# Kernel optimization log

Measured on AMD Instinct MI355X. Metric: run time of the kernel, lower is better.

Reference implementation:

```python
"""Hybrid decoder trunk of DEPTH post-norm (DeepNorm) layers. Each layer is a single mixer
sub-layer with three parallel head groups (Hymba-style) that all read the same adaLN-modulated
residual stream through one combined input projection:
  - RG-LRU (Griffin / Hawk) channel groups after a width-4 causal depthwise convolution
  - native sparse attention (compressed / top-k selected / sliding-window branches, ALiBi)
  - HGRN2 gated linear recurrence with state expansion, chunkwise form
Every group output is multiplied by its own SiLU gate path, the groups are concatenated over
the mixing width and mapped back by one output projection:
  x <- LayerNorm(alpha * x + (1 + gate_c) * W_out(concat(groups)))
Inputs:  x (BATCH, SEQ, D_MODEL) f32, c (BATCH, D_MODEL) f32, per-layer weights stacked on DEPTH.
Output:  (BATCH, SEQ, D_MODEL).
"""
import jax
import jax.numpy as jnp
from jax import lax
import numpy as np

D_MODEL = 4096
BATCH = 4
SEQ = 2048
DEPTH = 2

HEAD_DIM = 128
D_MIX = D_MODEL
D_RG = D_MIX // 4
D_NSA = D_MIX // 2
D_HG = D_MIX - D_RG - D_NSA

RG_BLOCKS = D_RG // HEAD_DIM
RG_CONV = 4
RG_C = 8.0

NSA_HEADS = D_NSA // HEAD_DIM
NSA_KV = 2
NSA_GROUP = NSA_HEADS // NSA_KV
CMP_LEN = 32
CMP_STRIDE = 16
CMP_HIDDEN = 256
SEL_LEN = 64
SEL_TOPN = 16
WINDOW = 512
Q_BLOCK = 64

HG_HEADS = D_HG // HEAD_DIM
HG_CHUNK = 64

ALPHA = (2.0 * DEPTH) ** 0.25
BETA = (8.0 * DEPTH) ** -0.25
ADA_SCALE = 0.1
LN_EPS = 1e-5
RMS_EPS = 1e-6
NEG_INF = -1e30
FORCE_SCORE = 1e9

KV_COLS = 2 * NSA_KV * HEAD_DIM
IN_SIZES = (D_RG, D_RG,
            D_NSA, KV_COLS, KV_COLS, KV_COLS, 3 * NSA_HEADS, D_NSA,
            D_HG, D_HG, D_HG, D_HG)
N_IN = sum(IN_SIZES)


def _layer_norm(x, g, b):
    xf = x.astype(jnp.float32)
    mu = jnp.mean(xf, axis=-1, keepdims=True)
    var = jnp.mean(jnp.square(xf - mu), axis=-1, keepdims=True)
    return ((xf - mu) * lax.rsqrt(var + LN_EPS)).astype(x.dtype) * g + b


def _masked_softmax(logits, valid):
    p = jax.nn.softmax(jnp.where(valid, logits, NEG_INF), axis=-1)
    return p * valid


def _alibi_slopes():
    h = np.arange(1, NSA_HEADS + 1, dtype=np.float32)
    s = np.power(np.float32(2.0), -8.0 * h / NSA_HEADS).astype(np.float32)
    return jnp.asarray(s.reshape(NSA_KV, NSA_GROUP))


def _causal_dwconv(x, w, b):
    T = x.shape[1]
    xp = jnp.pad(x, ((0, 0), (RG_CONV - 1, 0), (0, 0)))
    y = b
    for j in range(RG_CONV):
        y = y + xp[:, j:j + T] * w[j]
    return y


def _rg_lru(x, w_a, b_a, w_x, b_x, lam):
    B, T, _ = x.shape
    xb = x.reshape(B, T, RG_BLOCKS, HEAD_DIM)
    r = jax.nn.sigmoid(jnp.einsum('btnd,nde->btne', xb, w_a).reshape(B, T, D_RG) + b_a)
    i = jax.nn.sigmoid(jnp.einsum('btnd,nde->btne', xb, w_x).reshape(B, T, D_RG) + b_x)
    log_a = (-RG_C * jax.nn.softplus(-lam) * r).astype(jnp.float32)
    a = jnp.exp(log_a)
    mult = jnp.sqrt(-jnp.expm1(2.0 * log_a))
    mult = mult.at[:, 0].set(1.0)
    bx = mult * (i * x).astype(jnp.float32)

    def combine(left, right):
        a_l, b_l = left
        a_r, b_r = right
        return a_l * a_r, a_r * b_l + b_r

    _, h = lax.associative_scan(combine, (a, bx), axis=1)
    return h.astype(x.dtype)


def _nsa(q, kv_c, kv_s, kv_w, gate_logits, pe_k, pe_v, w1_k, w2_k, w1_v, w2_v):
    B, T, _ = q.shape
    dt = q.dtype
    f32 = jnp.float32
    G, R, D = NSA_KV, NSA_GROUP, HEAD_DIM
    scale = D ** -0.5
    slopes = _alibi_slopes()
    qh = q.reshape(B, T, G, R, D)

    def kv_split(kv):
        k, v = jnp.split(kv, 2, axis=-1)
        return k.reshape(B, T, G, D), v.reshape(B, T, G, D)

    kc, vc = kv_split(kv_c)
    ks, vs = kv_split(kv_s)
    kw, vw = kv_split(kv_w)
    t_pos = jnp.arange(T)

    n_cmp = (T - CMP_LEN) // CMP_STRIDE + 1
    cmp_idx = np.arange(n_cmp)[:, None] * CMP_STRIDE + np.arange(CMP_LEN)[None, :]

    def compress(k, pe, w1, w2):
        blk = k[:, cmp_idx] + pe[:, None, :]
        blk = blk.transpose(0, 1, 3, 2, 4).reshape(B, n_cmp, G, CMP_LEN * D)
        return jax.nn.silu(blk @ w1) @ w2

    k_cmp = compress(kc, pe_k, w1_k, w2_k)
    v_cmp = compress(vc, pe_v, w1_v, w2_v)
    cmp_end = jnp.asarray(cmp_idx[:, -1])
    d_cmp = (t_pos[:, None] - cmp_end[None, :]).astype(f32)
    lg_cmp = (jnp.einsum('btgrd,bjgd->bgrtj', qh, k_cmp).astype(f32) * scale
              - slopes[None, :, :, None, None] * d_cmp)
    p_cmp = _masked_softmax(lg_cmp, d_cmp >= 0)
    o_cmp = jnp.einsum('bgrtj,bjgd->btgrd', p_cmp.astype(dt), v_cmp)

    n_sel = T // SEL_LEN
    top_n = min(SEL_TOPN, n_sel)
    s_c = np.arange(n_cmp) * CMP_STRIDE
    s_s = np.arange(n_sel) * SEL_LEN
    overlap = np.clip(np.minimum(s_c[:, None] + CMP_LEN, s_s[None, :] + SEL_LEN)
                      - np.maximum(s_c[:, None], s_s[None, :]), 0, None).astype(np.float32) / CMP_LEN
    imp = jnp.einsum('bgrtj,jn->bgtn', p_cmp, jnp.asarray(overlap))
    n_ids = jnp.arange(n_sel)
    cur = t_pos // SEL_LEN
    future = jnp.asarray(s_s)[None, :] > t_pos[:, None]
    forced = (n_ids[None, :] == 0) | (n_ids[None, :] == cur[:, None]) | (n_ids[None, :] == cur[:, None] - 1)
    imp = jnp.where(future, NEG_INF, jnp.where(forced, FORCE_SCORE, imp))
    _, sel_idx = lax.top_k(imp, top_n)

    n_qb = T // Q_BLOCK
    q_blocks = qh.reshape(B, n_qb, Q_BLOCK, G, R, D).transpose(1, 0, 2, 3, 4, 5)
    idx_blocks = sel_idx.reshape(B, G, n_qb, Q_BLOCK, top_n).transpose(2, 0, 1, 3, 4)
    ks_blk = ks.reshape(B, n_sel, SEL_LEN, G, D).transpose(0, 3, 1, 2, 4)
    vs_blk = vs.reshape(B, n_sel, SEL_LEN, G, D).transpose(0, 3, 1, 2, 4)
    kw_pad = jnp.pad(kw, ((0, 0), (WINDOW, 0), (0, 0), (0, 0)))
    vw_pad = jnp.pad(vw, ((0, 0), (WINDOW, 0), (0, 0), (0, 0)))
    b_ix = jnp.arange(B)[:, None, None, None]
    g_ix = jnp.arange(G)[None, :, None, None]
    n_keys = top_n * SEL_LEN

    def block_fn(args):
        qb, idx, qb_i = args
        q0 = qb_i * Q_BLOCK
        tq = q0 + jnp.arange(Q_BLOCK)
        kg = ks_blk[b_ix, g_ix, idx]
        vg = vs_blk[b_ix, g_ix, idx]
        pos = idx[..., None] * SEL_LEN + jnp.arange(SEL_LEN)
        d_sel = (tq[None, None, :, None, None] - pos).reshape(B, G, 1, Q_BLOCK, n_keys).astype(f32)
        lg = jnp.einsum('bqgrd,bgqnld->bgrqnl', qb, kg).reshape(B, G, R, Q_BLOCK, n_keys).astype(f32) * scale
        p_sel = _masked_softmax(lg - slopes[None, :, :, None, None] * d_sel, d_sel >= 0)
        o_sel = jnp.einsum('bgrqk,bgqkd->bqgrd', p_sel.astype(dt), vg.reshape(B, G, Q_BLOCK, n_keys, D))
        kwin = lax.dynamic_slice_in_dim(kw_pad, q0, WINDOW + Q_BLOCK, axis=1)
        vwin = lax.dynamic_slice_in_dim(vw_pad, q0, WINDOW + Q_BLOCK, axis=1)
        kpos = q0 - WINDOW + jnp.arange(WINDOW + Q_BLOCK)
        d_win = tq[:, None] - kpos[None, :]
        valid = (d_win >= 0) & (d_win < WINDOW) & (kpos[None, :] >= 0)
        lw = (jnp.einsum('bqgrd,bkgd->bgrqk', qb, kwin).astype(f32) * scale
              - slopes[None, :, :, None, None] * d_win.astype(f32))
        p_win = _masked_softmax(lw, valid)
        o_win = jnp.einsum('bgrqk,bkgd->bqgrd', p_win.astype(dt), vwin)
        return o_sel, o_win

    o_sel, o_win = lax.map(block_fn, (q_blocks, idx_blocks, jnp.arange(n_qb)))
    o_sel = o_sel.transpose(1, 0, 2, 3, 4, 5).reshape(B, T, G, R, D)
    o_win = o_win.transpose(1, 0, 2, 3, 4, 5).reshape(B, T, G, R, D)

    g = jax.nn.sigmoid(gate_logits.reshape(B, T, G, R, 3))
    o = g[..., 0:1] * o_cmp + g[..., 1:2] * o_sel + g[..., 2:3] * o_win
    return o.reshape(B, T, D_NSA)


def _hgrn2(q, f_logit, v, out_gate, lb, norm_g):
    B, T, _ = q.shape
    dt = q.dtype
    f32 = jnp.float32
    n_ch = T // HG_CHUNK
    z = f_logit.astype(f32)
    lb = lb.astype(f32)
    log_f = jnp.logaddexp(jnp.log(lb), jnp.log1p(-lb) + jax.nn.log_sigmoid(z))
    k = (1.0 - lb) * jax.nn.sigmoid(-z)
    qs = jax.nn.silu(q.astype(f32))

    def chunks(a):
        return a.reshape(B, n_ch, HG_CHUNK, HG_HEADS, HEAD_DIM).transpose(1, 0, 2, 3, 4)

    qc, kc, vc, lfc = chunks(qs), chunks(k), chunks(v.astype(f32)), chunks(log_f)
    causal = jnp.tril(jnp.ones((HG_CHUNK, HG_CHUNK), dtype=bool))

    def step(S, inp):
        q_, k_, v_, lf = inp
        b = jnp.cumsum(lf, axis=1)
        b_last = b[:, -1]
        o_inter = jnp.einsum('bthk,bhkv->bthv', q_ * jnp.exp(b), S)
        diff = b[:, :, None] - b[:, None, :]
        decay = jnp.exp(jnp.where(causal[None, :, :, None, None], diff, -jnp.inf))
        A = jnp.einsum('bthk,btshk->bhts', q_, decay * k_[:, None])
        o_intra = jnp.einsum('bhts,bshv->bthv', A, v_)
        S = S * jnp.exp(b_last)[..., None] + jnp.einsum('bshk,bshv->bhkv', k_ * jnp.exp(b_last[:, None] - b), v_)
        return S, o_inter + o_intra

    S0 = jnp.zeros((B, HG_HEADS, HEAD_DIM, HEAD_DIM), f32)
    _, o = lax.scan(step, S0, (qc, kc, vc, lfc))
    o = o.transpose(1, 0, 2, 3, 4).reshape(B, T, HG_HEADS, HEAD_DIM)
    o = o * lax.rsqrt(jnp.mean(o * o, axis=-1, keepdims=True) + RMS_EPS) * norm_g.astype(f32)
    return (o.reshape(B, T, D_HG) * jax.nn.silu(out_gate.astype(f32))).astype(dt)


def setup_inputs(seed: int = 0) -> dict:
    key = jax.random.key(seed)
    ks = jax.random.split(key, 24)
    f32 = jnp.float32

    def nrm(k, shape, s):
        return jax.random.normal(k, shape, f32) * s

    a0 = jax.random.uniform(ks[11], (DEPTH, D_RG), f32, 0.9, 0.999) ** (1.0 / RG_C)
    return {
        "x": nrm(ks[0], (BATCH, SEQ, D_MODEL), 1.0),
        "c": nrm(ks[1], (BATCH, D_MODEL), 1.0),
        "w_ada": nrm(ks[2], (DEPTH, D_MODEL, 3 * D_MODEL), ADA_SCALE * D_MODEL ** -0.5),
        "b_ada": nrm(ks[3], (DEPTH, 3 * D_MODEL), 0.02),
        "w_in": nrm(ks[4], (DEPTH, D_MODEL, N_IN), D_MODEL ** -0.5),
        "rg_conv_w": nrm(ks[5], (DEPTH, RG_CONV, D_RG), RG_CONV ** -0.5),
        "rg_conv_b": nrm(ks[6], (DEPTH, D_RG), 0.02),
        "rg_w_a": nrm(ks[7], (DEPTH, RG_BLOCKS, HEAD_DIM, HEAD_DIM), HEAD_DIM ** -0.5),
        "rg_b_a": nrm(ks[8], (DEPTH, D_RG), 0.02),
        "rg_w_x": nrm(ks[9], (DEPTH, RG_BLOCKS, HEAD_DIM, HEAD_DIM), HEAD_DIM ** -0.5),
        "rg_b_x": nrm(ks[10], (DEPTH, D_RG), 0.02),
        "rg_lambda": jnp.log(a0) - jnp.log1p(-a0),
        "nsa_pe_k": nrm(ks[12], (DEPTH, CMP_LEN, HEAD_DIM), 0.1),
        "nsa_pe_v": nrm(ks[13], (DEPTH, CMP_LEN, HEAD_DIM), 0.1),
        "nsa_cmp_w1_k": nrm(ks[14], (DEPTH, CMP_LEN * HEAD_DIM, CMP_HIDDEN), (CMP_LEN * HEAD_DIM) ** -0.5),
        "nsa_cmp_w2_k": nrm(ks[15], (DEPTH, CMP_HIDDEN, HEAD_DIM), CMP_HIDDEN ** -0.5),
        "nsa_cmp_w1_v": nrm(ks[16], (DEPTH, CMP_LEN * HEAD_DIM, CMP_HIDDEN), (CMP_LEN * HEAD_DIM) ** -0.5),
        "nsa_cmp_w2_v": nrm(ks[17], (DEPTH, CMP_HIDDEN, HEAD_DIM), CMP_HIDDEN ** -0.5),
        "hg_lower_bounds": nrm(ks[18], (DEPTH, D_HG), 1.0),
        "hg_norm_g": 1.0 + nrm(ks[19], (DEPTH, HEAD_DIM), 0.02),
        "w_out": nrm(ks[20], (DEPTH, D_MIX, D_MODEL), BETA * D_MIX ** -0.5),
        "ln_g": 1.0 + nrm(ks[21], (DEPTH, D_MODEL), 0.02),
        "ln_b": nrm(ks[22], (DEPTH, D_MODEL), 0.02),
    }


def reference(x, c, w_ada, b_ada, w_in, rg_conv_w, rg_conv_b, rg_w_a, rg_b_a, rg_w_x, rg_b_x,
              rg_lambda, nsa_pe_k, nsa_pe_v, nsa_cmp_w1_k, nsa_cmp_w2_k, nsa_cmp_w1_v, nsa_cmp_w2_v,
              hg_lower_bounds, hg_norm_g, w_out, ln_g, ln_b):
    lbs = jnp.cumsum(jax.nn.softmax(hg_lower_bounds.astype(jnp.float32), axis=0), axis=0)
    lbs = lbs - lbs[0]
    splits = [int(s) for s in np.cumsum(IN_SIZES)[:-1]]
    for l in range(DEPTH):
        mod = c @ w_ada[l] + b_ada[l]
        shift, scale, gate = jnp.split(mod, 3, axis=-1)
        u = x * (1.0 + scale[:, None]) + shift[:, None]
        proj = u @ w_in[l]
        (rg_x, rg_g, nsa_q, kv_c, kv_s, kv_w, nsa_gl, nsa_g,
         hg_q, hg_f, hg_i, hg_g) = jnp.split(proj, splits, axis=-1)
        y_rg = _rg_lru(_causal_dwconv(rg_x, rg_conv_w[l], rg_conv_b[l]),
                       rg_w_a[l], rg_b_a[l], rg_w_x[l], rg_b_x[l], rg_lambda[l]) * jax.nn.silu(rg_g)
        y_nsa = _nsa(nsa_q, kv_c, kv_s, kv_w, nsa_gl, nsa_pe_k[l], nsa_pe_v[l],
                     nsa_cmp_w1_k[l], nsa_cmp_w2_k[l], nsa_cmp_w1_v[l], nsa_cmp_w2_v[l]) * jax.nn.silu(nsa_g)
        y_hg = _hgrn2(hg_q, hg_f, hg_i, hg_g, lbs[l], hg_norm_g[l])
        y = jnp.concatenate([y_rg, y_nsa, y_hg], axis=-1) @ w_out[l]
        x = _layer_norm(ALPHA * x + (1.0 + gate[:, None]) * y, ln_g[l], ln_b[l])
    return x
```

## Files before the change

kernel.hip:

```cpp
#include <hip/hip_runtime.h>
#include <cstdio>
#include <cstdint>
#define MK_SPLIT 0
#define PROBE_DUP -1
namespace pg8 {
#define PG8_LAS __attribute__((address_space(3)))
typedef unsigned short bf16_t;
typedef short bf16x8 __attribute__((ext_vector_type(8)));
typedef float f32x4 __attribute__((ext_vector_type(4)));
typedef unsigned u32x4 __attribute__((ext_vector_type(4)));
constexpr int BM = 256, BK = 64, HALF = 128, HTB = HALF * BK * 2  , STAGE_BYTES = 8 * HTB, NXCD = 8, WGM = 8;

__host__ __device__ __forceinline__ int lds_byte(int r, int c) { const int st = (r >> 4) * 2 + (c >> 5), rr = r & 15, cc = c & 31, ob = rr * 64 + cc * 2; return st * 1024 + (ob ^ (((ob >> 9) & 1) << 5)); }
__host__ __device__ __forceinline__ void stage_rc(int b, int& R, int& C) { const int st = b / 1024, sb = b % 1024, swz = sb ^ (((sb >> 9) & 1) << 5); R = (st >> 1) * 16 + swz / 64; C = (st & 1) * 32 + (swz % 64) / 2; }
__host__ __device__ __forceinline__ int perm32(int rho) { const int n = rho >> 4, i = rho & 15; return 8 * (i >> 2) + 4 * n + (i & 3); }

struct Unit { int pm, pn; };
struct Gemm { const bf16_t* A; const bf16_t* Bt; int M, N, K; };

struct StaticOrder {
    int nM, nN, nwg, G, c;
    __host__ __device__ void init(int M, int N, int G_, int c_) { nM = M / BM; nN = N / BM; nwg = nM * nN; G = G_; c = c_; }
    __host__ __device__ bool next(int i, Unit& u) const {
        const long L = (long)i * G + c; if (L >= nwg) return false;
        int wgid = (int)L; { const int q = nwg / NXCD, r = nwg % NXCD, xcd = wgid % NXCD, off = wgid / NXCD; wgid = (xcd < r ? xcd * (q + 1) : r * (q + 1) + (xcd - r) * q) + off; }
        const int nig = WGM * nN, gid = wgid / nig, fm = gid * WGM, gsz = (nM - fm) < WGM ? (nM - fm) : WGM;
        u.pm = fm + ((wgid % nig) % gsz); u.pn = (wgid % nig) / gsz; return true;
    }
    __device__ __forceinline__ void a_ready(const Unit&) const {}
    __device__ __forceinline__ void done(const Unit&) const {}
};

__device__ __forceinline__ unsigned cvt_pk_bf16(float lo, float hi) { unsigned r; asm volatile("v_cvt_pk_bf16_f32 %0, %1, %2" : "=v"(r) : "v"(lo), "v"(hi)); return r; }
typedef float f32x2 __attribute__((ext_vector_type(2)));

struct EpiBf16 {
    static constexpr bool PERM = true, AFTER_DRAIN = false;
    bf16_t* O; int ldc;
    __device__ __forceinline__ void operator()(const f32x4 (&acc)[2][2][4][2], const Unit& u, int wr, int wc, int fr, int fq) const {
        const int row0 = u.pm * BM + wr * 64 + fr; const int col0 = u.pn * BM + wc * 32 + 8 * fq;
#pragma unroll
        for (int ai = 0; ai < 2; ++ai)
#pragma unroll
            for (int m = 0; m < 4; ++m) { bf16_t* rowp = O + (size_t)(row0 + ai * HALF + m * 16) * ldc + col0;
#pragma unroll
                for (int bj = 0; bj < 2; ++bj) { const f32x4 v0 = acc[ai][bj][m][0], v1 = acc[ai][bj][m][1];
                    u32x4 w; w.x = cvt_pk_bf16(v0[0], v0[1]); w.y = cvt_pk_bf16(v0[2], v0[3]); w.z = cvt_pk_bf16(v1[0], v1[1]); w.w = cvt_pk_bf16(v1[2], v1[3]);
                    *(u32x4*)(rowp + bj * HALF) = w; } }
    }
};
struct EpiResid {
    static constexpr bool PERM = false, AFTER_DRAIN = false;
    const float* xres; float* V; const float* gate; int gate_stride; int rows_per_batch; int ldc; float alpha;
    __device__ __forceinline__ void operator()(const f32x4 (&acc)[2][2][4][2], const Unit& u, int wr, int wc, int fr, int fq) const {
        const int bidx = (u.pm * BM) / rows_per_batch; const int col0 = u.pn * BM + wc * 32 + 4 * fq;
        f32x4 gv[2][2];
#pragma unroll
        for (int bj = 0; bj < 2; ++bj)
#pragma unroll
            for (int n = 0; n < 2; ++n) gv[bj][n] = *(const f32x4*)(gate + (size_t)bidx * gate_stride + col0 + bj * HALF + n * 16) + 1.0f;
#pragma unroll
        for (int ai = 0; ai < 2; ++ai)
#pragma unroll
            for (int m = 0; m < 4; ++m) { const size_t off = (size_t)(u.pm * BM + ai * HALF + wr * 64 + m * 16 + fr) * ldc + col0;
#pragma unroll
                for (int bj = 0; bj < 2; ++bj)
#pragma unroll
                    for (int n = 0; n < 2; ++n) { const f32x4 xr = *(const f32x4*)(xres + off + bj * HALF + n * 16);
                        *(f32x4*)(V + off + bj * HALF + n * 16) = xr * alpha + gv[bj][n] * acc[ai][bj][m][n]; } }
    }
};
template <class Epi, class Sched, bool ALIGN_EPI = false, bool SP2 = false>
__device__ __forceinline__ void gemm_phase(PG8_LAS unsigned char* lds, const Gemm g, const Sched& S, const Epi& E) {
    int tid_ = threadIdx.x; asm volatile("" : "+v"(tid_));
    const int tid = tid_, wid = __builtin_amdgcn_readfirstlane(tid >> 6), lane = tid & 63, wr = wid >> 2, wc = wid & 3, fr = lane & 15, fq = lane >> 4;
    const int K = g.K, nt = K / BK;
    unsigned voffA[2], voffB[2];
#pragma unroll
    for (int i = 0; i < 2; ++i) { int R, C; stage_rc(tid * 16 + i * 8192, R, C); const int Rb = Epi::PERM ? ((R & ~31) + perm32(R & 31)) : R;
        voffA[i] = (unsigned)(R * K + C) * 2u; voffB[i] = (unsigned)(Rb * K + C) * 2u; }
    const size_t kstep = (size_t)(BK * 2);
    const size_t hstep = (size_t)HALF * K * 2;
    const size_t tstep = 2 * hstep;
    const unsigned ldsw = (unsigned)wid * 1024u;
    const int aoff = lds_byte(wr * 64 + fr, fq * 8), boff = lds_byte(wc * 32 + fr, fq * 8);
#define PG8_SA(b, h) (((b) * 2 + (h)) * HTB)
#define PG8_SB(b, h) ((4 + (b) * 2 + (h)) * HTB)
#define PG8_STAGE(bufoff, gbase, voff) do { _Pragma("unroll") for (int _i = 0; _i < 2; ++_i) \
        __builtin_amdgcn_global_load_lds((const unsigned*)((const char*)(gbase) + (voff)[_i]), (PG8_LAS unsigned*)(lds + (bufoff) + ldsw + _i * 8192), 16, 0, 0); } while (0)
#define PG8_LDA(dst, b, h) do { _Pragma("unroll") for (int m = 0; m < 4; ++m) _Pragma("unroll") for (int k = 0; k < 2; ++k) dst[m][k] = *(const PG8_LAS bf16x8*)(lds + PG8_SA(b, h) + aoff + m * 2048 + k * 1024); } while (0)
#define PG8_LDB(dst, b, h) do { _Pragma("unroll") for (int n = 0; n < 2; ++n) _Pragma("unroll") for (int k = 0; k < 2; ++k) dst[n][k] = *(const PG8_LAS bf16x8*)(lds + PG8_SB(b, h) + boff + n * 2048 + k * 1024); } while (0)
#define PG8_MMA(ai, bj, At, Bt) do { __builtin_amdgcn_s_setprio(1); _Pragma("unroll") for (int m = 0; m < 4; ++m) _Pragma("unroll") for (int n = 0; n < 2; ++n) _Pragma("unroll") for (int k = 0; k < 2; ++k) \
        acc[ai][bj][m][n] = __builtin_amdgcn_mfma_f32_16x16x32_bf16(Bt[n][k], At[m][k], acc[ai][bj][m][n], 0, 0, 0); __builtin_amdgcn_s_setprio(0); } while (0)
#define PG8_WAIT_V(n) asm volatile("s_waitcnt vmcnt(" #n ")" ::: "memory")
#define PG8_WAIT_L(n) asm volatile("s_waitcnt lgkmcnt(" #n ")" ::: "memory")
#define PG8_BAR __builtin_amdgcn_s_barrier()
#define PG8_SCHED __builtin_amdgcn_sched_barrier(0)
    Unit cur, nxt; int ui = 0;
    if (!S.next(0, cur)) return;
    f32x4 acc[2][2][4][2];
#pragma unroll
    for (int a = 0; a < 2; ++a)
#pragma unroll
        for (int b = 0; b < 2; ++b)
#pragma unroll
            for (int m = 0; m < 4; ++m)
#pragma unroll
                for (int n = 0; n < 2; ++n) acc[a][b][m][n] = (f32x4){0.f, 0.f, 0.f, 0.f};
    bf16x8 At[4][2], B0[2][2], B1[2][2];
    const char* cA = (const char*)g.A + (size_t)cur.pm * tstep; const char* cB = (const char*)g.Bt + (size_t)cur.pn * tstep;
    S.a_ready(cur);
    if constexpr (SP2) {
        PG8_STAGE(PG8_SB(0, 0), cB, voffB); PG8_STAGE(PG8_SB(0, 1), cB + hstep, voffB); PG8_STAGE(PG8_SA(0, 0), cA, voffA); PG8_STAGE(PG8_SA(0, 1), cA + hstep, voffA);
        if (wr == 1) PG8_BAR;
        PG8_WAIT_V(2); PG8_BAR;
        PG8_STAGE(PG8_SB(1, 0), cB + kstep, voffB); PG8_STAGE(PG8_SA(1, 0), cA + kstep, voffA); PG8_STAGE(PG8_SB(1, 1), cB + hstep + kstep, voffB);
        PG8_WAIT_V(6); PG8_BAR;
    } else {
        PG8_STAGE(PG8_SB(0, 0), cB, voffB); PG8_STAGE(PG8_SA(0, 0), cA, voffA); PG8_STAGE(PG8_SB(0, 1), cB + hstep, voffB); PG8_STAGE(PG8_SA(0, 1), cA + hstep, voffA);
        if (wr == 1) PG8_BAR;
        PG8_WAIT_V(4); PG8_BAR;
        PG8_STAGE(PG8_SB(1, 0), cB + kstep, voffB); PG8_STAGE(PG8_SA(1, 0), cA + kstep, voffA); PG8_STAGE(PG8_SB(1, 1), cB + hstep + kstep, voffB);
        PG8_WAIT_V(6); PG8_BAR;
    }
    for (;;) {
        const bool has_next = S.next(ui + 1, nxt);
        const char* nA = has_next ? (const char*)g.A + (size_t)nxt.pm * tstep : cA; const char* nB = has_next ? (const char*)g.Bt + (size_t)nxt.pn * tstep : cB;
        for (int t = 0; t < nt; t += 2) {
            const bool last = (t == nt - 2);
            const char* a1 = cA + (size_t)(t + 1) * kstep;
            const char* a2 = last ? nA : cA + (size_t)(t + 2) * kstep; const char* b2 = last ? nB : cB + (size_t)(t + 2) * kstep;
            const char* a3 = a2 + kstep; const char* b3 = b2 + kstep;
            if (last && has_next) S.a_ready(nxt);
            if constexpr (SP2) {
            PG8_LDB(B0, 0, 0); PG8_LDB(B1, 0, 1); PG8_SCHED; PG8_LDA(At, 0, 0); PG8_STAGE(PG8_SA(1, 1), a1 + hstep, voffA);
            PG8_WAIT_V(8); PG8_WAIT_L(0); PG8_BAR; PG8_MMA(0, 0, At, B0); PG8_MMA(0, 1, At, B1); PG8_BAR; PG8_SCHED;
            PG8_LDA(At, 0, 1); PG8_STAGE(PG8_SB(0, 0), b2, voffB); PG8_STAGE(PG8_SB(0, 1), b2 + hstep, voffB); PG8_STAGE(PG8_SA(0, 0), a2, voffA);
            PG8_WAIT_V(8); PG8_WAIT_L(0); PG8_BAR; PG8_MMA(1, 0, At, B0); PG8_MMA(1, 1, At, B1); PG8_BAR; PG8_SCHED;
            PG8_LDB(B0, 1, 0); PG8_LDB(B1, 1, 1); PG8_SCHED; PG8_LDA(At, 1, 0); PG8_STAGE(PG8_SA(0, 1), a2 + hstep, voffA);
            PG8_WAIT_V(8); PG8_WAIT_L(0); PG8_BAR; PG8_MMA(0, 0, At, B0); PG8_MMA(0, 1, At, B1); PG8_BAR; PG8_SCHED;
            PG8_LDA(At, 1, 1); PG8_STAGE(PG8_SB(1, 0), b3, voffB); PG8_STAGE(PG8_SB(1, 1), b3 + hstep, voffB); PG8_STAGE(PG8_SA(1, 0), a3, voffA);
            PG8_WAIT_V(8); PG8_WAIT_L(0); PG8_BAR; PG8_MMA(1, 0, At, B0); PG8_MMA(1, 1, At, B1); PG8_BAR; PG8_SCHED;
            } else {
            PG8_LDB(B0, 0, 0); PG8_SCHED; PG8_LDA(At, 0, 0); PG8_STAGE(PG8_SA(1, 1), a1 + hstep, voffA);
            PG8_WAIT_L(8); PG8_BAR; PG8_WAIT_L(0); PG8_MMA(0, 0, At, B0); PG8_BAR; PG8_SCHED;
            PG8_LDB(B1, 0, 1); PG8_STAGE(PG8_SB(0, 0), b2, voffB);
            PG8_BAR; PG8_WAIT_L(0); PG8_MMA(0, 1, At, B1); PG8_BAR;
            PG8_LDA(At, 0, 1); PG8_STAGE(PG8_SA(0, 0), a2, voffA);
            PG8_BAR; PG8_WAIT_L(0); PG8_MMA(1, 0, At, B0); PG8_BAR; PG8_SCHED;
            PG8_STAGE(PG8_SB(0, 1), b2 + hstep, voffB);
            PG8_WAIT_V(6); PG8_BAR; PG8_MMA(1, 1, At, B1); PG8_BAR;
            PG8_LDB(B0, 1, 0); PG8_SCHED; PG8_LDA(At, 1, 0); PG8_STAGE(PG8_SA(0, 1), a2 + hstep, voffA);
            PG8_WAIT_L(8); PG8_BAR; PG8_WAIT_L(0); PG8_MMA(0, 0, At, B0); PG8_BAR; PG8_SCHED;
            PG8_LDB(B1, 1, 1); PG8_STAGE(PG8_SB(1, 0), b3, voffB);
            PG8_BAR; PG8_WAIT_L(0); PG8_MMA(0, 1, At, B1); PG8_BAR;
            PG8_LDA(At, 1, 1); PG8_STAGE(PG8_SA(1, 0), a3, voffA);
            PG8_BAR; PG8_WAIT_L(0); PG8_MMA(1, 0, At, B0); PG8_BAR; PG8_SCHED;
            PG8_STAGE(PG8_SB(1, 1), b3 + hstep, voffB);
            PG8_WAIT_V(6); PG8_BAR; PG8_MMA(1, 1, At, B1); PG8_BAR;
            }
        }
        if constexpr (ALIGN_EPI) { if (wr == 0) PG8_BAR; }
        if constexpr (!Epi::AFTER_DRAIN) { E(acc, cur, wr, wc, fr, fq); S.done(cur); }
        if (!has_next) break;
#pragma unroll
        for (int a = 0; a < 2; ++a)
#pragma unroll
            for (int b = 0; b < 2; ++b)
#pragma unroll
                for (int m = 0; m < 4; ++m)
#pragma unroll
                    for (int n = 0; n < 2; ++n) acc[a][b][m][n] = (f32x4){0.f, 0.f, 0.f, 0.f};
        cur = nxt; cA = nA; cB = nB; ++ui;
        if constexpr (ALIGN_EPI) { if (wr == 1) PG8_BAR; }
    }
    PG8_WAIT_V(0);
    if constexpr (!ALIGN_EPI) { if (wr == 0) PG8_BAR; }
    PG8_BAR;
    if constexpr (Epi::AFTER_DRAIN) { E.fused(acc, cur, wr, wc, fr, fq, lds, wid, lane); S.done(cur); }
#undef PG8_SA
#undef PG8_SB
#undef PG8_STAGE
#undef PG8_LDA
#undef PG8_LDB
#undef PG8_MMA
#undef PG8_WAIT_V
#undef PG8_WAIT_L
#undef PG8_BAR
#undef PG8_SCHED
}
}

constexpr int DM = 4096, BATCH = 4, SEQ = 2048, DEPTH = 2, MROWS = BATCH * SEQ;
constexpr int HD = 128, D_RG = 1024, D_NSA = 2048, D_HG = 1024;
constexpr int NIN = 11824, NPAD = 12032;
constexpr int NHEADS = 16, NKV = 2, NGRP = 8;
constexpr int NCMP = 127, NSEL = 32, TOPN = 16, WINDOW = 512;
constexpr int PC_RGX = 0, PC_RGG = 1024, PC_Q = 2048, PC_KVC = 4096, PC_KVS = 4608, PC_KVW = 5120, PC_NSAG = 5632,
              PC_HGQ = 7680, PC_HGF = 8704, PC_HGI = 9728, PC_HGG = 10752, PC_GL = 11776;
constexpr float LN_EPS = 1e-5f, RMS_EPS = 1e-6f, ALPHA = 1.41421356237309515f;
constexpr float SM_SCALE = 0.088388347648318440f;
constexpr float LOG2E = 1.4426950408889634f;

constexpr size_t MiB = 1u << 20;
constexpr size_t WS_CTL = 0, CTL_ZERO_BYTES = 1 * MiB;
constexpr size_t WS_WIN  = 2 * MiB;
constexpr size_t WS_WOUT = 190 * MiB;
constexpr size_t WS_W1T  = 254 * MiB;
constexpr size_t WS_W2T  = 262 * MiB;
constexpr size_t WS_RGW  = 263 * MiB;
constexpr size_t WS_MOD  = 264 * MiB;
constexpr size_t WS_U    = 266 * MiB;
constexpr size_t WS_P    = 330 * MiB;
constexpr size_t WS_XRES = 518 * MiB;
constexpr size_t WS_V    = 646 * MiB;
constexpr size_t WS_YCAT = 774 * MiB;
constexpr size_t WS_OACC = 838 * MiB;
constexpr size_t WS_HS   = 902 * MiB;
constexpr size_t WS_HDEC = 966 * MiB;
constexpr size_t WS_RGSA = 967 * MiB;
constexpr size_t WS_RGSH = 967 * MiB + 512 * 1024;
constexpr size_t WS_RGC  = 968 * MiB;
constexpr size_t WS_KCMP = 969 * MiB;
constexpr size_t WS_VCMP = 969 * MiB + 256 * 1024;
constexpr size_t WS_SEL  = 970 * MiB;
constexpr size_t WS_END  = 972 * MiB;

constexpr int CW_TMO = 0;
constexpr int CW_BAR = 4096;
constexpr int CW_Q = 8192;

constexpr int RING_BYTES = 131072;
constexpr int LDSCTL_OFF = 143360, MISC_OFF = LDSCTL_OFF + 320;
constexpr int LDS_BYTES = 147456;
constexpr int NWAVES = 8;

#define GAS __attribute__((address_space(1)))
#define LAS __attribute__((address_space(3)))
typedef unsigned short bf16;
typedef unsigned v4u __attribute__((ext_vector_type(4)));
typedef unsigned v2u __attribute__((ext_vector_type(2)));
typedef float f32x4 __attribute__((ext_vector_type(4)));
typedef float f32x16 __attribute__((ext_vector_type(16)));
typedef short bf16x8 __attribute__((ext_vector_type(8)));
typedef short s16x4 __attribute__((ext_vector_type(4)));
typedef GAS unsigned gu32;
#define RLX_AGENT __ATOMIC_RELAXED, __HIP_MEMORY_SCOPE_AGENT
#define LDS_WAIT() asm volatile("s_waitcnt lgkmcnt(0)" ::: "memory")
#define VM_WAIT() asm volatile("s_waitcnt vmcnt(0)" ::: "memory")
#define SBAR() __builtin_amdgcn_sched_barrier(0)
__device__ __forceinline__ unsigned f2bf(float f) { unsigned u = __builtin_bit_cast(unsigned, f); return (u + 0x7fffu + ((u >> 16) & 1u)) >> 16; }
__device__ __forceinline__ unsigned pk2(float lo, float hi) { return f2bf(lo) | (f2bf(hi) << 16); }
__device__ __forceinline__ float bf2f(unsigned h) { return __builtin_bit_cast(float, h << 16); }
__device__ __forceinline__ float bflo(unsigned w) { return __builtin_bit_cast(float, w << 16); }
__device__ __forceinline__ float bfhi(unsigned w) { return __builtin_bit_cast(float, w & 0xffff0000u); }
__device__ __forceinline__ float sigm(float x) { return 1.0f / (1.0f + __expf(-x)); }
__device__ __forceinline__ float silu(float x) { return x / (1.0f + __expf(-x)); }
__device__ __forceinline__ int crow(int r, int hi) { return (r & 3) + 8 * (r >> 2) + 4 * hi; }
__device__ __forceinline__ unsigned cvtpk(float lo, float hi) { unsigned r; asm volatile("v_cvt_pk_bf16_f32 %0, %1, %2" : "=v"(r) : "v"(lo), "v"(hi)); return r; }
__device__ __forceinline__ float wave_sum(float v) {
#pragma unroll
    for (int o = 1; o < 64; o <<= 1) v += __shfl_xor(v, o);
    return v;
}
#define XB_TMO      128
#define XB_XCNT(j)  (256  + 64 * (j))
#define XB_XSUB(j)  (1280 + 64 * (j))
#define XB_XGEN(j)  (2304 + 64 * (j))
#define XB_TOP      3328
#define XB_TOPGEN   3392
#define XCD_BAR_WORDS 3456
#define XB_SPIN_CAP (1u << 18)

__device__ __forceinline__ unsigned xb_ld(unsigned* p)              { return __hip_atomic_load(p, __ATOMIC_RELAXED, __HIP_MEMORY_SCOPE_AGENT); }
__device__ __forceinline__ unsigned xb_add(unsigned* p, unsigned v) { return __hip_atomic_fetch_add(p, v, __ATOMIC_RELAXED, __HIP_MEMORY_SCOPE_AGENT); }
__device__ __forceinline__ unsigned xb_xcc_id() { return (unsigned)__builtin_amdgcn_s_getreg((3 << 11) | 20) & 0xFu; }
#define XB_SPIN(cond, bar) do { unsigned _sp = 0; while (cond) { __builtin_amdgcn_s_sleep(1); \
    if ((++_sp & 255u) == 0u) { if (xb_ld(&(bar)[XB_TMO])) break; if (_sp > XB_SPIN_CAP) { atomicAdd(&(bar)[XB_TMO], 1u); break; } } } } while (0)

struct XcdBarrier {
    unsigned* bar; unsigned x;
    volatile LAS unsigned* st;
};

__device__ __forceinline__ XcdBarrier xcd_barrier_post(unsigned* bar, volatile LAS unsigned* st) {
    XcdBarrier b; b.bar = bar; b.x = xb_xcc_id(); b.st = st;
    if (threadIdx.x == 0) (void)xb_add(&bar[XB_XCNT(b.x)], 1u);
    return b;
}
__device__ __forceinline__ void xcd_barrier_complete(unsigned* bar, unsigned x, unsigned& nloc, unsigned& nx) {
    const unsigned G = gridDim.x * gridDim.y * gridDim.z;
    unsigned sum, cnt, mine, sp = 0u;
    for (;;) {
        sum = 0u; cnt = 0u; mine = 0u;
#pragma unroll 1
        for (unsigned j = 0; j < 16; ++j) { const unsigned c = xb_ld(&bar[XB_XCNT(j)]); sum += c; cnt += (c > 0u) ? 1u : 0u; mine = (j == x) ? c : mine; }
        if (sum == G) break;
        __builtin_amdgcn_s_sleep(1);
        if ((++sp & 255u) == 0u) { if (xb_ld(&bar[XB_TMO])) break; if (sp > XB_SPIN_CAP) { atomicAdd(&bar[XB_TMO], 1u); break; } }
    }
    nloc = mine > 0u ? mine : 1u; nx = cnt > 0u ? cnt : 1u;
}

__device__ __forceinline__ void xcd_barrier(const XcdBarrier& b) {
    asm volatile("s_waitcnt vmcnt(0)" ::: "memory");
    __syncthreads();
    if (threadIdx.x == 0) {
        unsigned* bar = b.bar;
        __builtin_amdgcn_s_waitcnt(0);
        unsigned nloc = b.st[0], nx = b.st[1];
        if (nloc == 0u) { xcd_barrier_complete(bar, b.x, nloc, nx); b.st[0] = nloc; b.st[1] = nx; }
        const unsigned old = xb_add(&bar[XB_XSUB(b.x)], 1u);
        const unsigned gen = old / nloc;
        if (old + 1u == (gen + 1u) * nloc) {
            __builtin_amdgcn_fence(__ATOMIC_RELEASE, "agent");
            asm volatile("s_waitcnt vmcnt(0)" ::: "memory");
            const unsigned og = xb_add(&bar[XB_TOP], 1u);
            const unsigned tg = og / nx;
            if (og + 1u == (tg + 1u) * nx) xb_add(&bar[XB_TOPGEN], 1u);
            else XB_SPIN(xb_ld(&bar[XB_TOPGEN]) == tg, bar);
            __builtin_amdgcn_fence(__ATOMIC_ACQUIRE, "agent");
            xb_add(&bar[XB_XGEN(b.x)], 1u);
            asm volatile("s_waitcnt vmcnt(0)" ::: "memory");
        } else {
            XB_SPIN(xb_ld(&bar[XB_XGEN(b.x)]) == gen, bar);
            __builtin_amdgcn_fence(__ATOMIC_ACQUIRE, "agent");
            asm volatile("s_waitcnt vmcnt(0)" ::: "memory");
        }
    }
    __syncthreads();
}

struct Frame {
    LAS unsigned char* lds;
    volatile LAS unsigned* MISC;
    gu32* ctl;
    int tid, lane, wave, vcu, G;
    unsigned char* ws; float* out;
    const float* const* in;
};
__device__ __forceinline__ bf16* ws_bf(const Frame& F, size_t off) { return (bf16*)(F.ws + off); }
__device__ __forceinline__ float* ws_f(const Frame& F, size_t off) { return (float*)(F.ws + off); }

__device__ __forceinline__ int launder_u(int v) { asm volatile("" : "+v"(v)); return __builtin_amdgcn_readfirstlane(v); }
template <class T> __device__ __forceinline__ T* launder_p(T* p) { const unsigned long long a = (unsigned long long)p;
    const unsigned lo = (unsigned)launder_u((int)(unsigned)a), hi = (unsigned)launder_u((int)(unsigned)(a >> 32)); return (T*)(((unsigned long long)hi << 32) | lo); }
__device__ __forceinline__ void launder(Frame& F) {
    F.ws = launder_p(F.ws); F.out = launder_p(F.out); F.ctl = (gu32*)launder_p((unsigned*)F.ctl);
    F.G = launder_u(F.G); F.vcu = launder_u(F.vcu);
    { const unsigned lb = (unsigned)launder_u((int)(unsigned)(uintptr_t)F.lds); F.lds = (LAS unsigned char*)(uintptr_t)lb; F.MISC = (volatile LAS unsigned*)(F.lds + MISC_OFF); }
    { int t = threadIdx.x; asm volatile("" : "+v"(t)); F.tid = t; F.lane = t & 63; F.wave = __builtin_amdgcn_readfirstlane(t >> 6); }
}

__device__ __forceinline__ int q_next(Frame& F, int qid) {
    __syncthreads();
    if (F.tid == 0) F.MISC[0] = __hip_atomic_fetch_add(F.ctl + CW_Q + 64 * qid, 1u, RLX_AGENT);
    __syncthreads();
    return (int)F.MISC[0];
}

__device__ __forceinline__ int win_src_col(int np) { return np < 5632 ? np : (np < 11776 ? np + 48 : (np < 11824 ? np - 11776 + 5632 : -1)); }
template <int MODE>
__device__ __forceinline__ void transpose_item(const float* W, int K, int N, bf16* WT, LAS float* scr, int kb, int nb, int lane) {
    const int k0 = 64 * kb, n0 = 64 * nb, rr = lane >> 4, cq = lane & 15;
    int nsrc = n0 + 4 * cq; if (MODE == 1) nsrc = win_src_col(nsrc);
    const float* src = W + (size_t)(k0 + rr) * N + (nsrc >= 0 ? nsrc : 0);
    f32x4 v[16];
#pragma unroll
    for (int i = 0; i < 16; ++i) v[i] = (nsrc >= 0) ? *(const GAS f32x4*)(src + (size_t)(4 * i) * N) : (f32x4){0.f, 0.f, 0.f, 0.f};
#pragma unroll
    for (int i = 0; i < 16; ++i) { LAS float* d = scr + (4 * i + rr) * 65 + 4 * cq; d[0] = v[i][0]; d[1] = v[i][1]; d[2] = v[i][2]; d[3] = v[i][3]; }
    LDS_WAIT(); asm volatile("" ::: "memory");
    const int c = lane & 7;
#pragma unroll
    for (int j = 0; j < 8; ++j) { const int n = (lane >> 3) + 8 * j; const LAS float* s = scr + (8 * c) * 65 + n;
        v4u o; o.x = pk2(s[0 * 65], s[1 * 65]); o.y = pk2(s[2 * 65], s[3 * 65]); o.z = pk2(s[4 * 65], s[5 * 65]); o.w = pk2(s[6 * 65], s[7 * 65]);
        *(GAS v4u*)(WT + (size_t)(n0 + n) * K + k0 + 8 * c) = o; }
    LDS_WAIT(); asm volatile("" ::: "memory");
}

__device__ __forceinline__ void ada_item(Frame& F, int item) {
    const int l = item / 384, n0 = (item % 384) * 32;
    const float* W = F.in[2] + (size_t)l * DM * 12288;
    const LAS float* cl = (const LAS float*)F.lds;
    LAS float* red = (LAS float*)(F.lds + 65536);
    const int kq = F.lane >> 3, nq = F.lane & 7;
    f32x4 acc[4];
#pragma unroll
    for (int b = 0; b < 4; ++b) acc[b] = (f32x4){0.f, 0.f, 0.f, 0.f};
#pragma unroll 8
    for (int i = 0; i < 64; ++i) {
        const int k = 64 * i + 8 * F.wave + kq;
        const f32x4 w = *(const GAS f32x4*)(W + (size_t)k * 12288 + n0 + 4 * nq);
#pragma unroll
        for (int b = 0; b < 4; ++b) acc[b] += w * cl[b * DM + k];
    }
#pragma unroll
    for (int b = 0; b < 4; ++b)
#pragma unroll
        for (int e = 0; e < 4; ++e) { float v = acc[b][e]; v += __shfl_xor(v, 8); v += __shfl_xor(v, 16); v += __shfl_xor(v, 32);
            if (kq == 0) red[(F.wave * 4 + b) * 32 + 4 * nq + e] = v; }
    __syncthreads();
    if (F.tid < 128) { const int b = F.tid >> 5, n = F.tid & 31; float s = 0.f;
#pragma unroll
        for (int w = 0; w < 8; ++w) s += red[(w * 4 + b) * 32 + n];
        ws_f(F, WS_MOD)[(size_t)(l * 4 + b) * 12288 + n0 + n] = s + F.in[3][l * 12288 + n0 + n]; }
    __syncthreads();
}

__device__ __forceinline__ void p0_prologue(Frame& F) {
    { LAS float* cl = (LAS float*)F.lds;
      for (int i = F.tid; i < 4 * DM / 4; i += NWAVES * 64) ((LAS f32x4*)cl)[i] = ((const GAS f32x4*)F.in[1])[i];
      __syncthreads();
      for (int it = F.vcu; it < 768; it += F.G) ada_item(F, it);
      __syncthreads(); }
    LAS float* scr = (LAS float*)(F.lds + F.wave * 16640);
    const int gw = F.vcu * NWAVES + F.wave, NGW = F.G * NWAVES;
    constexpr int I_WIN = 64 * (NPAD / 64), I_WOUT = 64 * (DM / 64), I_W1 = 64 * 4, I_W2 = 4 * 2, I_RG = 2 * 2;
    constexpr int NIT = 2 * I_WIN + 2 * I_WOUT + 4 * I_W1 + 4 * I_W2 + 32 * I_RG;
    for (int it = gw; it < NIT; it += NGW) {
        int r = it;
        if (r < 2 * I_WIN) { const int l = r / I_WIN; r -= l * I_WIN; const int nblk = NPAD / 64;
            transpose_item<1>(F.in[4] + (size_t)l * DM * NIN, DM, NIN, ws_bf(F, WS_WIN) + (size_t)l * NPAD * DM, scr, r / nblk, r % nblk, F.lane); continue; }
        r -= 2 * I_WIN;
        if (r < 2 * I_WOUT) { const int l = r / I_WOUT; r -= l * I_WOUT; const int nblk = DM / 64;
            transpose_item<0>(F.in[20] + (size_t)l * DM * DM, DM, DM, ws_bf(F, WS_WOUT) + (size_t)l * DM * DM, scr, r / nblk, r % nblk, F.lane); continue; }
        r -= 2 * I_WOUT;
        if (r < 4 * I_W1) { const int lk = r / I_W1; r -= lk * I_W1; const int l = lk >> 1, kv = lk & 1;
            transpose_item<0>((kv ? F.in[16] : F.in[14]) + (size_t)l * 4096 * 256, 4096, 256, ws_bf(F, WS_W1T) + (size_t)lk * 256 * 4096, scr, r / 4, r % 4, F.lane); continue; }
        r -= 4 * I_W1;
        if (r < 4 * I_W2) { const int lk = r / I_W2; r -= lk * I_W2; const int l = lk >> 1, kv = lk & 1;
            transpose_item<0>((kv ? F.in[17] : F.in[15]) + (size_t)l * 256 * 128, 256, 128, ws_bf(F, WS_W2T) + (size_t)lk * 128 * 256, scr, r / 2, r % 2, F.lane); continue; }
        r -= 4 * I_W2;
        { const int mi = r / I_RG; r -= mi * I_RG; const int l = mi >> 4, gate = (mi >> 3) & 1, n = mi & 7;
            transpose_item<0>((gate ? F.in[9] : F.in[7]) + (size_t)(l * 8 + n) * 128 * 128, 128, 128, ws_bf(F, WS_RGW) + (size_t)mi * 128 * 128, scr, r / 2, r % 2, F.lane); }
    }
    { const int g = F.vcu * NWAVES * 64 + F.tid;
      if (g < 2 * 8 * 128 / 2) { const int kv = g >> 9, rest = g & 511, bg = rest >> 6, e = rest & 63;
          ((unsigned*)(F.ws + (kv ? WS_VCMP : WS_KCMP)))[(size_t)(bg * 128 + 127) * 64 + e] = 0u; } }
}

__device__ __forceinline__ void p1_u0(Frame& F) {
    const int gw = F.vcu * NWAVES + F.wave, NGW = F.G * NWAVES;
    const float* mod = ws_f(F, WS_MOD);
    bf16* U = ws_bf(F, WS_U);
    for (int m = gw; m < MROWS; m += NGW) {
        const int b = m / SEQ;
        const GAS f32x4* xr = (const GAS f32x4*)(F.in[0] + (size_t)m * DM);
        const GAS f32x4* sh = (const GAS f32x4*)(mod + (size_t)b * 12288);
        const GAS f32x4* sc = (const GAS f32x4*)(mod + (size_t)b * 12288 + DM);
        GAS v2u* o = (GAS v2u*)(U + (size_t)m * DM);
#pragma unroll 4
        for (int j = 0; j < 16; ++j) { const int idx = 64 * j + F.lane; const f32x4 v = xr[idx] * (sc[idx] + 1.0f) + sh[idx];
            v2u w; w.x = pk2(v[0], v[1]); w.y = pk2(v[2], v[3]); o[idx] = w; }
    }
}

__device__ __forceinline__ void ln_phase(Frame& F, int l, float* xout, bool unext) {
    const int gw = F.vcu * NWAVES + F.wave, NGW = F.G * NWAVES;
    const float* Vb = ws_f(F, WS_V);
    const float* mod = ws_f(F, WS_MOD) + (size_t)(l + 1) * 4 * 12288;
    bf16* U = ws_bf(F, WS_U);
    const GAS f32x4* g4 = (const GAS f32x4*)(F.in[21] + (size_t)l * DM);
    const GAS f32x4* b4 = (const GAS f32x4*)(F.in[22] + (size_t)l * DM);
    for (int m = gw; m < MROWS; m += NGW) {
        const int b = m / SEQ;
        const GAS f32x4* vr = (const GAS f32x4*)(Vb + (size_t)m * DM);
        f32x4 v[16]; float s = 0.f;
#pragma unroll
        for (int j = 0; j < 16; ++j) { v[j] = vr[64 * j + F.lane]; s += (v[j][0] + v[j][1]) + (v[j][2] + v[j][3]); }
        const float mean = wave_sum(s) * (1.0f / DM); float s2 = 0.f;
#pragma unroll
        for (int j = 0; j < 16; ++j) { v[j] = v[j] - mean; s2 += (v[j][0] * v[j][0] + v[j][1] * v[j][1]) + (v[j][2] * v[j][2] + v[j][3] * v[j][3]); }
        const float rstd = 1.0f / sqrtf(wave_sum(s2) * (1.0f / DM) + LN_EPS);
        GAS f32x4* xo = (GAS f32x4*)(xout + (size_t)m * DM);
        if (unext) {
            const GAS f32x4* sh = (const GAS f32x4*)(mod + (size_t)b * 12288);
            const GAS f32x4* sc = (const GAS f32x4*)(mod + (size_t)b * 12288 + DM);
            GAS v2u* o = (GAS v2u*)(U + (size_t)m * DM);
#pragma unroll
            for (int j = 0; j < 16; ++j) { const int idx = 64 * j + F.lane; const f32x4 y = v[j] * rstd * g4[idx] + b4[idx]; xo[idx] = y;
                const f32x4 u = y * (sc[idx] + 1.0f) + sh[idx]; v2u w; w.x = pk2(u[0], u[1]); w.y = pk2(u[2], u[3]); o[idx] = w; }
        } else {
#pragma unroll
            for (int j = 0; j < 16; ++j) { const int idx = 64 * j + F.lane; xo[idx] = v[j] * rstd * g4[idx] + b4[idx]; }
        }
    }
}

__device__ __forceinline__ f32x16 mfma32(bf16x8 a, bf16x8 b, f32x16 c) { return __builtin_amdgcn_mfma_f32_32x32x16_bf16(a, b, c, 0, 0, 0); }
__device__ __forceinline__ f32x4 mfma16(bf16x8 a, bf16x8 b, f32x4 c) { return __builtin_amdgcn_mfma_f32_16x16x32_bf16(a, b, c, 0, 0, 0); }
__device__ __forceinline__ bf16x8 as_bf16x8(v4u w) { return __builtin_bit_cast(bf16x8, w); }

template <int PASS>
__device__ __forceinline__ void rg_item(Frame& F, int l, int item) {
    const int n = item & 7, c = (item >> 3) & 31, b = item >> 8;
    LAS float* xcf = (LAS float*)(F.lds);
    LAS bf16*  xcb = (LAS bf16*)(F.lds + 32768);
    LAS float* aL  = (LAS float*)(F.lds + 50176);
    LAS float* bxL = (LAS float*)(F.lds + 82944);
    LAS float* qs  = (LAS float*)(F.lds + 115712);
    const bf16* P = ws_bf(F, WS_P);
    const int d = F.tid & 127, tq = F.tid >> 7, ch = n * 128 + d;
    const size_t rowbase = (size_t)b * SEQ + 64 * c;
    {
        const float w0 = F.in[5][(l * 4 + 0) * 1024 + ch], w1 = F.in[5][(l * 4 + 1) * 1024 + ch], w2 = F.in[5][(l * 4 + 2) * 1024 + ch],
                    w3 = F.in[5][(l * 4 + 3) * 1024 + ch], cb = F.in[6][l * 1024 + ch];
        float xv[19];
#pragma unroll
        for (int i = 0; i < 19; ++i) { const int tl = 64 * c + 16 * tq - 3 + i; xv[i] = (tl >= 0) ? bf2f(P[((size_t)b * SEQ + tl) * NPAD + PC_RGX + ch]) : 0.f; }
#pragma unroll
        for (int i = 0; i < 16; ++i) { const float y = cb + w0 * xv[i] + w1 * xv[i + 1] + w2 * xv[i + 2] + w3 * xv[i + 3]; const int t = 16 * tq + i;
            xcf[t * 128 + d] = y; xcb[t * 136 + d] = (bf16)f2bf(y); }
    }
    __syncthreads();
    {
        const int rt = F.wave & 1, ct = F.wave >> 1, r32 = F.lane & 31, hi = F.lane >> 5;
        const bf16* WA = ws_bf(F, WS_RGW) + (size_t)((l * 2 + 0) * 8 + n) * 16384;
        const bf16* WX = ws_bf(F, WS_RGW) + (size_t)((l * 2 + 1) * 8 + n) * 16384;
        f32x16 ga = {}, gx = {};
#pragma unroll
        for (int s = 0; s < 8; ++s) {
            const bf16x8 a = *(const LAS bf16x8*)(xcb + (32 * rt + r32) * 136 + 16 * s + 8 * hi);
            const bf16x8 wa = *(const GAS bf16x8*)(WA + (32 * ct + r32) * 128 + 16 * s + 8 * hi);
            const bf16x8 wx = *(const GAS bf16x8*)(WX + (32 * ct + r32) * 128 + 16 * s + 8 * hi);
            ga = mfma32(a, wa, ga); gx = mfma32(a, wx, gx);
        }
        const int e = 32 * ct + r32, che = n * 128 + e;
        const float ba_ = F.in[8][l * 1024 + che], bx_ = F.in[10][l * 1024 + che], lam = F.in[11][l * 1024 + che];
        const float sp8 = 8.0f * log1pf(__expf(-lam));
#pragma unroll
        for (int r = 0; r < 16; ++r) { const int t = 32 * rt + crow(r, hi);
            const float rg = sigm(ga[r] + ba_), ig = sigm(gx[r] + bx_);
            const float la = -sp8 * rg; const float a = __expf(la); float mult = sqrtf(-expm1f(2.0f * la)); if (c == 0 && t == 0) mult = 1.0f;
            aL[t * 128 + e] = a; bxL[t * 128 + e] = mult * ig * xcf[t * 128 + e]; }
    }
    __syncthreads();
    {
        float av[16], bv[16];
#pragma unroll
        for (int i = 0; i < 16; ++i) { av[i] = aL[(16 * tq + i) * 128 + d]; bv[i] = bxL[(16 * tq + i) * 128 + d]; }
        float Ap = 1.0f, H = 0.f;
#pragma unroll
        for (int i = 0; i < 16; ++i) { H = av[i] * H + bv[i]; Ap *= av[i]; }
        qs[(tq * 128 + d) * 2 + 0] = Ap; qs[(tq * 128 + d) * 2 + 1] = H;
        __syncthreads();
        float hin = 0.f, atot = 1.0f;
        if (PASS == 3) hin = ws_f(F, WS_RGC)[(size_t)(b * 32 + c) * 1024 + ch];
        for (int q = 0; q < tq; ++q) { const float aq = qs[(q * 128 + d) * 2], hq = qs[(q * 128 + d) * 2 + 1]; hin = aq * hin + hq; atot *= aq; }
        if (PASS == 1) {
            if (tq == 3) { ws_f(F, WS_RGSA)[(size_t)(b * 32 + c) * 1024 + ch] = atot * Ap; ws_f(F, WS_RGSH)[(size_t)(b * 32 + c) * 1024 + ch] = Ap * hin + H; }
        } else {
            bf16* Y = ws_bf(F, WS_YCAT);
            float h = hin;
#pragma unroll
            for (int i = 0; i < 16; ++i) { h = av[i] * h + bv[i]; const size_t row = rowbase + 16 * tq + i;
                const float gt = bf2f(P[row * NPAD + PC_RGG + ch]);
                Y[row * DM + ch] = (bf16)f2bf(h * silu(gt)); }
        }
    }
    __syncthreads();
}
__device__ __forceinline__ void rg_pass2(Frame& F) {
    const int g = F.vcu * NWAVES * 64 + F.tid;
    if (g < BATCH * D_RG) { const int b = g >> 10, ch = g & 1023; float h = 0.f;
        const float* A = ws_f(F, WS_RGSA); const float* Hh = ws_f(F, WS_RGSH); float* C = ws_f(F, WS_RGC);
#pragma unroll 8
        for (int c = 0; c < 32; ++c) { const size_t idx = (size_t)(b * 32 + c) * 1024 + ch; C[idx] = h; h = A[idx] * h + Hh[idx]; } }
}

__device__ __forceinline__ float hg_lower_bound(const Frame& F, int l, int ch) {
    if (l == 0) return 0.f;
    return 1.0f / (1.0f + __expf(F.in[18][ch] - F.in[18][1024 + ch]));
}
__device__ __forceinline__ void hg_fk(float z, float lb, int l, float& lf, float& kk) {
    if (l == 0) { lf = fminf(z, 0.f) - log1pf(__expf(-fabsf(z))); kk = sigm(-z); }
    else { const float sg = sigm(z); lf = __logf(lb + (1.0f - lb) * sg); kk = (1.0f - lb) * sigm(-z); }
}
__device__ __forceinline__ void hg1_item(Frame& F, int l, int item) {
    const int c = item & 31, bh = item >> 5, b = bh >> 3, h = bh & 7;
    LAS float* part = (LAS float*)(F.lds);
    LAS bf16* kdT = (LAS bf16*)(F.lds + 2048);
    LAS bf16* vT  = (LAS bf16*)(F.lds + 2048 + 18432);
    const bf16* P = ws_bf(F, WS_P);
    const int k = F.tid & 127, tq = F.tid >> 7, ch = h * 128 + k;
    const size_t row0 = (size_t)b * SEQ + 64 * c + 16 * tq;
    const float lb = hg_lower_bound(F, l, ch);
    float lf[16], kk[16]; float ps = 0.f;
#pragma unroll
    for (int i = 0; i < 16; ++i) { const float z = bf2f(P[(row0 + i) * NPAD + PC_HGF + ch]); hg_fk(z, lb, l, lf[i], kk[i]); ps += lf[i]; }
    part[tq * 128 + k] = ps;
    unsigned vv[8];
#pragma unroll
    for (int i = 0; i < 8; ++i) { const unsigned lo = P[(row0 + 2 * i) * NPAD + PC_HGI + ch], hi2 = P[(row0 + 2 * i + 1) * NPAD + PC_HGI + ch]; vv[i] = lo | (hi2 << 16); }
    *(LAS v4u*)(vT + k * 72 + 16 * tq) = (v4u){vv[0], vv[1], vv[2], vv[3]};
    *(LAS v4u*)(vT + k * 72 + 16 * tq + 8) = (v4u){vv[4], vv[5], vv[6], vv[7]};
    __syncthreads();
    {
        float off = 0.f, tot = 0.f;
#pragma unroll
        for (int q = 0; q < 4; ++q) { const float pq = part[q * 128 + k]; tot += pq; if (q < tq) off += pq; }
        float run = off; unsigned w[8];
#pragma unroll
        for (int i = 0; i < 8; ++i) { run += lf[2 * i]; const float k0 = kk[2 * i] * __expf(tot - run); run += lf[2 * i + 1]; const float k1 = kk[2 * i + 1] * __expf(tot - run); w[i] = pk2(k0, k1); }
        *(LAS v4u*)(kdT + k * 72 + 16 * tq) = (v4u){w[0], w[1], w[2], w[3]};
        *(LAS v4u*)(kdT + k * 72 + 16 * tq + 8) = (v4u){w[4], w[5], w[6], w[7]};
        if (tq == 0) ws_f(F, WS_HDEC)[(size_t)item * 128 + k] = __expf(tot);
    }
    __syncthreads();
    {
        const int vt = F.wave >> 1, kt0 = 2 * (F.wave & 1), r32 = F.lane & 31, hi = F.lane >> 5;
        f32x16 a0 = {}, a1 = {};
#pragma unroll
        for (int s = 0; s < 4; ++s) {
            const bf16x8 a = *(const LAS bf16x8*)(vT + (32 * vt + r32) * 72 + 16 * s + 8 * hi);
            const bf16x8 b0 = *(const LAS bf16x8*)(kdT + (32 * kt0 + r32) * 72 + 16 * s + 8 * hi);
            const bf16x8 b1 = *(const LAS bf16x8*)(kdT + (32 * (kt0 + 1) + r32) * 72 + 16 * s + 8 * hi);
            a0 = mfma32(a, b0, a0); a1 = mfma32(a, b1, a1);
        }
        float* HS = ws_f(F, WS_HS) + (size_t)item * 16384;
#pragma unroll
        for (int r = 0; r < 16; ++r) { const int v = 32 * vt + crow(r, hi); HS[v * 128 + 32 * kt0 + r32] = a0[r]; HS[v * 128 + 32 * kt0 + 32 + r32] = a1[r]; }
    }
    __syncthreads();
}
__device__ __forceinline__ void hg_pass2(Frame& F) {
    float* HS = ws_f(F, WS_HS); const float* DEC = ws_f(F, WS_HDEC);
    for (int g = F.vcu * NWAVES * 64 + F.tid; g < 32 * 4096; g += F.G * NWAVES * 64) {
        const int bh = g >> 12, e4 = g & 4095, k4 = (e4 & 31) * 4;
        f32x4 S = {0.f, 0.f, 0.f, 0.f};
#pragma unroll 8
        for (int c = 0; c < 32; ++c) { GAS f32x4* p = (GAS f32x4*)(HS + ((size_t)(bh * 32 + c) * 16384) + e4 * 4);
            const f32x4 tmp = *p; const f32x4 d4 = *(const GAS f32x4*)(DEC + (size_t)(bh * 32 + c) * 128 + k4); *p = S; S = S * d4 + tmp; }
    }
}
__device__ __forceinline__ void hg3_item(Frame& F, int l, int item) {
    const int c = item & 31, bh = item >> 5, b = bh >> 3, h = bh & 7;
    LAS float* part = (LAS float*)(F.lds);
    LAS bf16* qi   = (LAS bf16*)(F.lds + 2048);
    LAS bf16* qd1  = (LAS bf16*)(F.lds + 19456);
    LAS bf16* kd00 = (LAS bf16*)(F.lds + 28160);
    LAS bf16* kd10 = (LAS bf16*)(F.lds + 36864);
    LAS bf16* kd11 = (LAS bf16*)(F.lds + 45568);
    LAS bf16* sT   = (LAS bf16*)(F.lds + 54272);
    LAS bf16* vT   = (LAS bf16*)(F.lds + 89088);
    LAS bf16* Abf  = (LAS bf16*)(F.lds + 107520);
    LAS float* ssq = (LAS float*)(F.lds + 116736);
    const bf16* P = ws_bf(F, WS_P);
    const int k = F.tid & 127, tq = F.tid >> 7, ch = h * 128 + k;
    const size_t row0 = (size_t)b * SEQ + 64 * c + 16 * tq;
    const float lb = hg_lower_bound(F, l, ch);
    float lf[16], kk[16], qv[16]; float ps = 0.f;
#pragma unroll
    for (int i = 0; i < 16; ++i) { const float z = bf2f(P[(row0 + i) * NPAD + PC_HGF + ch]); hg_fk(z, lb, l, lf[i], kk[i]); ps += lf[i];
        qv[i] = silu(bf2f(P[(row0 + i) * NPAD + PC_HGQ + ch])); }
    part[tq * 128 + k] = ps;
    {
        unsigned vv[8];
#pragma unroll
        for (int i = 0; i < 8; ++i) { const unsigned lo = P[(row0 + 2 * i) * NPAD + PC_HGI + ch], hi2 = P[(row0 + 2 * i + 1) * NPAD + PC_HGI + ch]; vv[i] = lo | (hi2 << 16); }
        *(LAS v4u*)(vT + k * 72 + 16 * tq) = (v4u){vv[0], vv[1], vv[2], vv[3]};
        *(LAS v4u*)(vT + k * 72 + 16 * tq + 8) = (v4u){vv[4], vv[5], vv[6], vv[7]};
    }
    {
        const int v = F.tid >> 2, k0 = (F.tid & 3) * 32;
        const GAS f32x4* src = (const GAS f32x4*)(ws_f(F, WS_HS) + (size_t)item * 16384 + v * 128 + k0);
#pragma unroll
        for (int j = 0; j < 4; ++j) { const f32x4 x0 = src[2 * j], x1 = src[2 * j + 1];
            *(LAS v4u*)(sT + v * 136 + k0 + 8 * j) = (v4u){pk2(x0[0], x0[1]), pk2(x0[2], x0[3]), pk2(x1[0], x1[1]), pk2(x1[2], x1[3])}; }
    }
    __syncthreads();
    {
        float off = 0.f;
#pragma unroll
        for (int q = 0; q < 4; ++q) { const float pq = part[q * 128 + k]; if (q < tq) off += pq; }
        const float bref1 = part[k] + part[128 + k];
        float run = off;
#pragma unroll
        for (int i = 0; i < 16; ++i) { run += lf[i]; const int t = 16 * tq + i;
            qi[t * 136 + k] = (bf16)f2bf(qv[i] * __expf(run));
            if (tq < 2) { kd00[t * 136 + k] = (bf16)f2bf(kk[i] * __expf(-run)); kd10[t * 136 + k] = (bf16)f2bf(kk[i] * __expf(bref1 - run)); }
            else { qd1[(t - 32) * 136 + k] = (bf16)f2bf(qv[i] * __expf(run - bref1)); kd11[(t - 32) * 136 + k] = (bf16)f2bf(kk[i] * __expf(bref1 - run)); } }
    }
    __syncthreads();
    const int r32 = F.lane & 31, hi = F.lane >> 5;
    if (F.wave < 4) {
        const int I = (F.wave == 0 || F.wave == 3) ? 0 : 1, J = (F.wave == 2 || F.wave == 3) ? 1 : 0;
        f32x16 a = {};
        if (F.wave != 3) {
            const LAS bf16* Aop = (F.wave == 0) ? qi : qd1;
            const LAS bf16* Bop = (F.wave == 0) ? kd00 : (F.wave == 1 ? kd10 : kd11);
#pragma unroll
            for (int s = 0; s < 8; ++s) a = mfma32(*(const LAS bf16x8*)(Aop + r32 * 136 + 16 * s + 8 * hi), *(const LAS bf16x8*)(Bop + r32 * 136 + 16 * s + 8 * hi), a);
        }
#pragma unroll
        for (int r = 0; r < 16; ++r) { const int tt = crow(r, hi); float x = a[r]; if (I == J && r32 > tt) x = 0.f;
            Abf[(32 * I + tt) * 72 + 32 * J + r32] = (bf16)f2bf(x); }
    }
    __syncthreads();
    {
        const int I = F.wave & 1, vt = F.wave >> 1;
        f32x16 o = {};
#pragma unroll
        for (int s = 0; s < 8; ++s) o = mfma32(*(const LAS bf16x8*)(qi + (32 * I + r32) * 136 + 16 * s + 8 * hi), *(const LAS bf16x8*)(sT + (32 * vt + r32) * 136 + 16 * s + 8 * hi), o);
#pragma unroll
        for (int s = 0; s < 4; ++s) if (s < 2 * (I + 1)) o = mfma32(*(const LAS bf16x8*)(Abf + (32 * I + r32) * 72 + 16 * s + 8 * hi), *(const LAS bf16x8*)(vT + (32 * vt + r32) * 72 + 16 * s + 8 * hi), o);
#pragma unroll
        for (int r = 0; r < 16; ++r) { float ss = o[r] * o[r];
            ss += __shfl_xor(ss, 1); ss += __shfl_xor(ss, 2); ss += __shfl_xor(ss, 4); ss += __shfl_xor(ss, 8); ss += __shfl_xor(ss, 16);
            if (r32 == 0) ssq[(32 * I + crow(r, hi)) * 4 + vt] = ss; }
        __syncthreads();
        const int v = 32 * vt + r32; const float ng = F.in[19][l * 128 + v];
        bf16* Y = ws_bf(F, WS_YCAT);
#pragma unroll
        for (int r = 0; r < 16; ++r) { const int t = 32 * I + crow(r, hi);
            const float tot = (ssq[t * 4] + ssq[t * 4 + 1]) + (ssq[t * 4 + 2] + ssq[t * 4 + 3]);
            const float rs = 1.0f / sqrtf(tot * (1.0f / 128.0f) + RMS_EPS);
            const size_t row = (size_t)b * SEQ + 64 * c + t;
            const float gt = silu(bf2f(P[row * NPAD + PC_HGG + h * 128 + v]));
            Y[row * DM + 3072 + h * 128 + v] = (bf16)f2bf(o[r] * rs * ng * gt); }
    }
    __syncthreads();
}

__device__ __forceinline__ void cmp_item(Frame& F, int l, int item) {
    const int kv = item >> 6, rt = item & 63;
    const int arow = F.lane & 15, kq = F.lane >> 4;
    LAS float* slots = (LAS float*)F.lds;
    LAS bf16* hbf = (LAS bf16*)(F.lds + 65536);
    const bf16* P = ws_bf(F, WS_P);
    int rho = rt * 16 + arow; if (rho > 1015) rho = 1015;
    const int b = rho / 254, rem = rho - b * 254, j = rem >> 1, g = rem & 1;
    const bf16* xrow = P + ((size_t)b * SEQ + 16 * j) * NPAD + PC_KVC + kv * 256 + g * 128;
    const bf16* W1T = ws_bf(F, WS_W1T) + (size_t)(l * 2 + kv) * 256 * 4096;
    const float* pe = (kv ? F.in[13] : F.in[12]) + l * 32 * 128;
    f32x4 acc[16];
#pragma unroll
    for (int n = 0; n < 16; ++n) acc[n] = (f32x4){0.f, 0.f, 0.f, 0.f};
    for (int li = 0; li < 4; ++li) { const int lidx = 4 * F.wave + li;
#pragma unroll
        for (int ds = 0; ds < 4; ++ds) { const int d = 32 * ds + 8 * kq;
            const v4u xa = *(const GAS v4u*)(xrow + (size_t)lidx * NPAD + d);
            const f32x4 p0 = *(const GAS f32x4*)(pe + lidx * 128 + d), p1 = *(const GAS f32x4*)(pe + lidx * 128 + d + 4);
            v4u aw; aw.x = pk2(bflo(xa.x) + p0[0], bfhi(xa.x) + p0[1]); aw.y = pk2(bflo(xa.y) + p0[2], bfhi(xa.y) + p0[3]);
            aw.z = pk2(bflo(xa.z) + p1[0], bfhi(xa.z) + p1[1]); aw.w = pk2(bflo(xa.w) + p1[2], bfhi(xa.w) + p1[3]);
            const bf16x8 a = as_bf16x8(aw); const int kbase = lidx * 128 + d;
#pragma unroll
            for (int n = 0; n < 16; ++n) { const bf16x8 bb = *(const GAS bf16x8*)(W1T + (size_t)(16 * n + arow) * 4096 + kbase); acc[n] = mfma16(a, bb, acc[n]); }
        } }
    if (F.wave >= 4) {
#pragma unroll
        for (int n = 0; n < 16; ++n)
#pragma unroll
            for (int rg = 0; rg < 4; ++rg) slots[((F.wave - 4) * 16 + 4 * kq + rg) * 256 + 16 * n + arow] = acc[n][rg]; }
    __syncthreads();
    if (F.wave < 4) {
#pragma unroll
        for (int n = 0; n < 16; ++n)
#pragma unroll
            for (int rg = 0; rg < 4; ++rg) slots[(F.wave * 16 + 4 * kq + rg) * 256 + 16 * n + arow] += acc[n][rg]; }
    __syncthreads();
#pragma unroll
    for (int e = 0; e < 8; ++e) { const int idx = F.tid * 8 + e; const float s = (slots[idx] + slots[4096 + idx]) + (slots[8192 + idx] + slots[12288 + idx]);
        hbf[(idx >> 8) * 264 + (idx & 255)] = (bf16)f2bf(silu(s)); }
    __syncthreads();
    {
        const bf16* W2T = ws_bf(F, WS_W2T) + (size_t)(l * 2 + kv) * 128 * 256;
        f32x4 a2 = {0.f, 0.f, 0.f, 0.f};
#pragma unroll
        for (int ks = 0; ks < 8; ++ks) { const bf16x8 a = *(const LAS bf16x8*)(hbf + arow * 264 + 32 * ks + 8 * kq);
            const bf16x8 bb = *(const GAS bf16x8*)(W2T + (size_t)(16 * F.wave + arow) * 256 + 32 * ks + 8 * kq); a2 = mfma16(a, bb, a2); }
        bf16* CMP = ws_bf(F, kv ? WS_VCMP : WS_KCMP);
#pragma unroll
        for (int rg = 0; rg < 4; ++rg) { const int rho2 = rt * 16 + 4 * kq + rg;
            if (rho2 < 1016) { const int b2 = rho2 / 254, rem2 = rho2 - b2 * 254, j2 = rem2 >> 1, g2 = rem2 & 1;
                CMP[((size_t)(b2 * 2 + g2) * 128 + j2) * 128 + 16 * F.wave + arow] = (bf16)f2bf(a2[rg]); } }
    }
    __syncthreads();
}

#define KSWZ(row, colB) ((row) * 256 + ((colB) ^ (((row) & 7) << 4)))
__device__ __forceinline__ int v_st(int k, int c) { const int kk = (k & ~0xC) | ((k & 4) << 1) | ((k & 8) >> 1); return ((kk >> 3) * 4 + (c >> 5)) * 512 + ((kk & 7) * 32 + (c & 31)) * 2; }
__device__ __forceinline__ int v_rd_base(int lane) { return ((lane & 3) << 3) | (((lane >> 2) & 3) << 6) | (((lane >> 4) & 1) << 5) | (((lane >> 5) & 1) << 8); }
constexpr int v_rd_off(int d0, int ks, int half) { return d0 * 512 + ks * 4096 + half * 2048; }
template <int OFF> __device__ __forceinline__ s16x4 tr_read(int vb) {
    s16x4 r; asm volatile("ds_read_b64_tr_b16 %0, %1 offset:%2" : "=&v"(r) : "v"(vb), "i"(OFF) : "memory"); return r;
}
template <int D0> __device__ __forceinline__ void pv_one(f32x16& od, int vb, bf16x8 pa0, bf16x8 pa1, bf16x8 pa2, bf16x8 pa3) {
    const s16x4 l0 = tr_read<v_rd_off(D0, 0, 0)>(vb), h0 = tr_read<v_rd_off(D0, 0, 1)>(vb), l1 = tr_read<v_rd_off(D0, 1, 0)>(vb), h1 = tr_read<v_rd_off(D0, 1, 1)>(vb);
    const s16x4 l2 = tr_read<v_rd_off(D0, 2, 0)>(vb), h2 = tr_read<v_rd_off(D0, 2, 1)>(vb), l3 = tr_read<v_rd_off(D0, 3, 0)>(vb), h3 = tr_read<v_rd_off(D0, 3, 1)>(vb);
    asm volatile("s_waitcnt lgkmcnt(0)" ::: "memory"); SBAR();
#define PK(L, H) (bf16x8){L[0], L[1], L[2], L[3], H[0], H[1], H[2], H[3]}
    od = mfma32(pa0, PK(l0, h0), od);
    od = mfma32(pa1, PK(l1, h1), od);
    od = mfma32(pa2, PK(l2, h2), od);
    od = mfma32(pa3, PK(l3, h3), od);
#undef PK
}
__device__ __forceinline__ void pv_d0(f32x16* o, int vb, bf16x8 pa0, bf16x8 pa1, bf16x8 pa2, bf16x8 pa3) {
    pv_one<0>(o[0], vb, pa0, pa1, pa2, pa3); pv_one<1>(o[1], vb, pa0, pa1, pa2, pa3); pv_one<2>(o[2], vb, pa0, pa1, pa2, pa3); pv_one<3>(o[3], vb, pa0, pa1, pa2, pa3);
}
__device__ __forceinline__ void qkt(f32x16& p0, f32x16& p1, const LAS char* Ks, const bf16x8* qr, int r32, int hi) {
    p0 = f32x16{}; p1 = f32x16{};
#pragma unroll
    for (int d0 = 0; d0 < 8; ++d0) { const int cb = (d0 * 16 + hi * 8) * 2;
        const bf16x8 b0 = *(const LAS bf16x8*)(Ks + KSWZ(r32, cb));
        const bf16x8 b1 = *(const LAS bf16x8*)(Ks + KSWZ(32 + r32, cb));
        p0 = mfma32(b0, qr[d0], p0);
        p1 = mfma32(b1, qr[d0], p1); }
}
__device__ __forceinline__ void p_to_frag(const f32x16& p0, const f32x16& p1, bf16x8& pa0, bf16x8& pa1, bf16x8& pa2, bf16x8& pa3) {
#define PK4(P, BASE, OUT) do { unsigned a0 = cvtpk(P[BASE + 0], P[BASE + 1]), a1 = cvtpk(P[BASE + 2], P[BASE + 3]);   \
    unsigned b0 = cvtpk(P[BASE + 4], P[BASE + 5]), b1 = cvtpk(P[BASE + 6], P[BASE + 7]);                              \
    auto r0 = __builtin_amdgcn_permlane32_swap(a0, b0, false, false); auto r1 = __builtin_amdgcn_permlane32_swap(a1, b1, false, false); \
    v4u w = {r0[0], r1[0], r0[1], r1[1]}; OUT = as_bf16x8(w); } while (0)
    PK4(p0, 0, pa0); PK4(p0, 8, pa1); PK4(p1, 0, pa2); PK4(p1, 8, pa3);
#undef PK4
}
__device__ __forceinline__ float half_swap_max(float v) { auto rr = __builtin_amdgcn_permlane32_swap(__float_as_uint(v), __float_as_uint(v), false, false); return fmaxf(__uint_as_float(rr[0]), __uint_as_float(rr[1])); }
__device__ __forceinline__ float half_swap_sum(float v) { auto rr = __builtin_amdgcn_permlane32_swap(__float_as_uint(v), __float_as_uint(v), false, false); return __uint_as_float(rr[0]) + __uint_as_float(rr[1]); }

struct KVRegs { v4u k0, k1, v0, v1; };
__device__ __forceinline__ void kv_load(KVRegs& R, const bf16* Kg, const bf16* Vg, size_t ld, int sr, int sc) {
    R.k0 = *(const GAS v4u*)(Kg + (size_t)sr * ld + sc); R.k1 = *(const GAS v4u*)(Kg + (size_t)(32 + sr) * ld + sc);
    R.v0 = *(const GAS v4u*)(Vg + (size_t)sr * ld + sc); R.v1 = *(const GAS v4u*)(Vg + (size_t)(32 + sr) * ld + sc);
}
__device__ __forceinline__ void kv_write(const KVRegs& R, LAS char* Kl, LAS char* Vl, int sr, int sc) {
    *(LAS v4u*)(Kl + KSWZ(sr, sc * 2)) = R.k0; *(LAS v4u*)(Kl + KSWZ(32 + sr, sc * 2)) = R.k1;
    *(LAS v4u*)(Vl + v_st(sr, sc)) = R.v0; *(LAS v4u*)(Vl + v_st(32 + sr, sc)) = R.v1;
}
constexpr int koff(int r) { return (r & 3) + 8 * (r >> 2); }
template <int MODE>
__device__ __forceinline__ void sm_tile(f32x16& p0, f32x16& p1, int dist0, bool rowsel, float C1, float C2, float& m, float& l, float& alpha) {
    float pmax = -1e30f;
#pragma unroll
    for (int r = 0; r < 16; ++r) { const int d = dist0 - koff(r); const bool ok = (MODE == 0) ? (rowsel && d >= 0) : (d >= 0 && d < WINDOW);
        const float lg = ok ? fmaf(p0[r], C1, -C2 * (float)d) : -1e30f; p0[r] = lg; pmax = fmaxf(pmax, lg); }
#pragma unroll
    for (int r = 0; r < 16; ++r) { const int d = dist0 - 32 - koff(r); const bool ok = (MODE == 0) ? (rowsel && d >= 0) : (d >= 0 && d < WINDOW);
        const float lg = ok ? fmaf(p1[r], C1, -C2 * (float)d) : -1e30f; p1[r] = lg; pmax = fmaxf(pmax, lg); }
    pmax = half_swap_max(pmax);
    const float mn = fmaxf(m, pmax);
    alpha = __builtin_amdgcn_exp2f(m - mn);
    const float mref = (mn < -1e29f) ? 0.f : mn;
    float ps = 0.f;
#pragma unroll
    for (int r = 0; r < 16; ++r) { p0[r] = __builtin_amdgcn_exp2f(p0[r] - mref); ps += p0[r]; }
#pragma unroll
    for (int r = 0; r < 16; ++r) { p1[r] = __builtin_amdgcn_exp2f(p1[r] - mref); ps += p1[r]; }
    ps = half_swap_sum(ps);
    l = l * alpha + ps; m = mn;
}
__device__ __forceinline__ void sm_tile_cmp(f32x16& p0, f32x16& p1, int dist0, float C1, float C2, float& m, float& l, float& alpha) {
    float pmax = -1e30f;
#pragma unroll
    for (int r = 0; r < 16; ++r) { const int d = dist0 - 16 * koff(r); const float lg = (d >= 0) ? fmaf(p0[r], C1, -C2 * (float)d) : -1e30f; p0[r] = lg; pmax = fmaxf(pmax, lg); }
#pragma unroll
    for (int r = 0; r < 16; ++r) { const int d = dist0 - 512 - 16 * koff(r); const float lg = (d >= 0) ? fmaf(p1[r], C1, -C2 * (float)d) : -1e30f; p1[r] = lg; pmax = fmaxf(pmax, lg); }
    pmax = half_swap_max(pmax);
    const float mn = fmaxf(m, pmax);
    alpha = __builtin_amdgcn_exp2f(m - mn);
    const float mref = (mn < -1e29f) ? 0.f : mn;
    float ps = 0.f;
#pragma unroll
    for (int r = 0; r < 16; ++r) { p0[r] = __builtin_amdgcn_exp2f(p0[r] - mref); ps += p0[r]; }
#pragma unroll
    for (int r = 0; r < 16; ++r) { p1[r] = __builtin_amdgcn_exp2f(p1[r] - mref); ps += p1[r]; }
    ps = half_swap_sum(ps);
    l = l * alpha + ps; m = mn;
}
__device__ __forceinline__ void sm_tile_fast(f32x16& p0, f32x16& p1, float base, float C1, float C2, float& m, float& l, float& alpha) {
    float pmax = -1e30f;
#pragma unroll
    for (int r = 0; r < 16; ++r) { const float lg = fmaf(p0[r], C1, fmaf((float)koff(r), C2, base)); p0[r] = lg; pmax = fmaxf(pmax, lg); }
#pragma unroll
    for (int r = 0; r < 16; ++r) { const float lg = fmaf(p1[r], C1, fmaf((float)(koff(r) + 32), C2, base)); p1[r] = lg; pmax = fmaxf(pmax, lg); }
    pmax = half_swap_max(pmax);
    const float mn = fmaxf(m, pmax);
    alpha = __builtin_amdgcn_exp2f(m - mn);
    const float mref = (mn < -1e29f) ? 0.f : mn;
    float ps = 0.f;
#pragma unroll
    for (int r = 0; r < 16; ++r) { p0[r] = __builtin_amdgcn_exp2f(p0[r] - mref); ps += p0[r]; }
#pragma unroll
    for (int r = 0; r < 16; ++r) { p1[r] = __builtin_amdgcn_exp2f(p1[r] - mref); ps += p1[r]; }
    ps = half_swap_sum(ps);
    l = l * alpha + ps; m = mn;
}
__device__ __forceinline__ void o_rescale(f32x16* o, float a, LAS float* al_l, int r32, int hi) {
    if (__any(a < 1.0f)) { if (hi == 0) al_l[r32] = a; LDS_WAIT();
#pragma unroll
        for (int r = 0; r < 16; ++r) { const float s = al_l[crow(r, hi)];
#pragma unroll
            for (int d = 0; d < 4; ++d) o[d][r] *= s; }
        LDS_WAIT(); }
}
__device__ __forceinline__ void row_bcast16(float v, float* out16, LAS float* li_l, int r32, int hi) {
    if (hi == 0) li_l[r32] = v; LDS_WAIT();
#pragma unroll
    for (int r = 0; r < 16; ++r) out16[r] = li_l[crow(r, hi)];
    LDS_WAIT();
}

__device__ __forceinline__ void nsa_cmp_item(Frame& F, int l, int item) {
    const int qb = item & 31, g = (item >> 5) & 1, b = item >> 6, q0 = 64 * qb;
    const int ntile = (4 * qb + 3) > 64 ? 2 : 1;
    LAS char* Kl = (LAS char*)F.lds;
    LAS float* impP = (LAS float*)(F.lds + 67584);
    const bf16* P = ws_bf(F, WS_P);
    const int r32 = F.lane & 31, hi = F.lane >> 5;
    {   const int sr = F.tid >> 4, sc = (F.tid & 15) * 8;
        const bf16* KC = ws_bf(F, WS_KCMP) + (size_t)(b * 2 + g) * 128 * 128;
        for (int tl = 0; tl < ntile; ++tl) { const v4u k0 = *(const GAS v4u*)(KC + (size_t)(tl * 64 + sr) * 128 + sc), k1 = *(const GAS v4u*)(KC + (size_t)(tl * 64 + 32 + sr) * 128 + sc);
            *(LAS v4u*)(Kl + tl * 16384 + KSWZ(sr, sc * 2)) = k0; *(LAS v4u*)(Kl + tl * 16384 + KSWZ(32 + sr, sc * 2)) = k1; } }
    __syncthreads();
    const int hg = g * 8 + F.wave;
    const float slope = exp2f(-0.5f * (float)(hg + 1));
    for (int qh = 0; qh < 2; ++qh) {
        const int t = q0 + 32 * qh + r32; const size_t row = (size_t)b * SEQ + t;
        bf16x8 qr[8];
#pragma unroll
        for (int d0 = 0; d0 < 8; ++d0) qr[d0] = *(const GAS bf16x8*)(P + row * NPAD + PC_Q + hg * 128 + 16 * d0 + 8 * hi);
        f32x16 p0, p1, p2, p3;
        qkt(p0, p1, Kl, qr, r32, hi);
        if (ntile == 2) qkt(p2, p3, Kl + 16384, qr, r32, hi); else { p2 = f32x16{}; p3 = f32x16{}; }
        const int base0 = t - 31 - 64 * hi; float mx = -1e30f;
#define LG(Pv, SH) _Pragma("unroll") for (int r = 0; r < 16; ++r) { const int d = base0 - (SH) - 16 * koff(r); const float lg = (d >= 0) ? (Pv[r] * SM_SCALE - slope * (float)d) : -1e30f; Pv[r] = lg; mx = fmaxf(mx, lg); }
        LG(p0, 0) LG(p1, 512) LG(p2, 1024) LG(p3, 1536)
#undef LG
        mx = half_swap_max(mx);
        const float mref = (mx < -1e29f) ? 0.f : mx; float sum = 0.f;
#define EX(Pv) _Pragma("unroll") for (int r = 0; r < 16; ++r) { Pv[r] = __expf(Pv[r] - mref); sum += Pv[r]; }
        EX(p0) EX(p1) EX(p2) EX(p3)
#undef EX
        sum = half_swap_sum(sum);
        const float inv = sum > 0.f ? 1.0f / sum : 0.f;
#define SC(Pv, S) _Pragma("unroll") for (int r = 0; r < 16; ++r) Pv[r] *= (S);
        SC(p0, inv) SC(p1, inv) SC(p2, inv) SC(p3, inv)
        {   float cg[16], sp[16];
#define GRP(Pv, GB) _Pragma("unroll") for (int i = 0; i < 4; ++i) { sp[(GB) + i] = 0.5f * Pv[4 * i + 3]; cg[(GB) + i] = (Pv[4 * i] + Pv[4 * i + 1]) + (Pv[4 * i + 2] + sp[(GB) + i]); }
            GRP(p0, 0) GRP(p1, 4) GRP(p2, 8) GRP(p3, 12)
#undef GRP
            float oth[16];
#pragma unroll
            for (int G = 0; G < 16; ++G) oth[G] = __shfl_xor(sp[G], 32);
#pragma unroll
            for (int G = 0; G < 16; ++G) { float v = cg[G]; if (hi) v += oth[G]; else if (G > 0) v += oth[G - 1];
                impP[(F.wave * 64 + 32 * qh + r32) * 32 + 2 * G + hi] = v; }
        }
#undef SC
    }
    __syncthreads();
    LAS float* impS = (LAS float*)F.lds;
    const int q = F.tid >> 3, sub = F.tid & 7;
#pragma unroll
    for (int e = 0; e < 4; ++e) { const int n = 4 * sub + e; float s = 0.f;
#pragma unroll
        for (int w = 0; w < 8; ++w) s += impP[(w * 64 + q) * 32 + n];
        if (n > qb) s = -1e30f; else if (n == 0 || n == qb || n == qb - 1) s = 1e9f;
        impS[q * 33 + n] = s; }
    __syncthreads();
    {   float mine[4]; int rank[4];
#pragma unroll
        for (int e = 0; e < 4; ++e) { mine[e] = impS[q * 33 + 4 * sub + e]; rank[e] = 0; }
        for (int mI = 0; mI < 32; ++mI) { const float sm = impS[q * 33 + mI];
#pragma unroll
            for (int e = 0; e < 4; ++e) rank[e] += (sm > mine[e] || (sm == mine[e] && mI < 4 * sub + e)) ? 1 : 0; }
        unsigned bits = 0u;
#pragma unroll
        for (int e = 0; e < 4; ++e) if (rank[e] < TOPN && (4 * sub + e) <= qb) bits |= 1u << (4 * sub + e);
        bits |= __shfl_xor(bits, 1); bits |= __shfl_xor(bits, 2); bits |= __shfl_xor(bits, 4);
        if (sub == 0) ((unsigned*)(F.ws + WS_SEL))[(size_t)(b * 2 + g) * SEQ + q0 + q] = bits;
    }
    __syncthreads();
}

__device__ __forceinline__ void kv_src_offsets(int tid, size_t ld, unsigned (&ko)[2], unsigned (&vo)[2]) {
#pragma unroll
    for (int p = 0; p < 2; ++p) { const int L = p * 8192 + tid * 16;
        const int row = L >> 8, cB = (L & 255) ^ ((row & 7) << 4); ko[p] = (unsigned)(row * ld + (cB >> 1));
        const int sub = L >> 9, within = (L & 511) >> 1, kk = (sub >> 2) * 8 + (within >> 5), c = (sub & 3) * 32 + (within & 31);
        const int k = (kk & ~0xC) | ((kk & 4) << 1) | ((kk & 8) >> 1); vo[p] = (unsigned)(k * ld + c); }
}
__device__ __forceinline__ void kv_stage(const bf16* Kt, const bf16* Vt, const unsigned (&ko)[2], const unsigned (&vo)[2], LAS char* slot, int wave) {
#pragma unroll
    for (int p = 0; p < 2; ++p) __builtin_amdgcn_global_load_lds((const unsigned*)(Kt + ko[p]), (LAS unsigned*)(slot + p * 8192 + wave * 1024), 16, 0, 0);
#pragma unroll
    for (int p = 0; p < 2; ++p) __builtin_amdgcn_global_load_lds((const unsigned*)(Vt + vo[p]), (LAS unsigned*)(slot + 16384 + p * 8192 + wave * 1024), 16, 0, 0);
}
__device__ __forceinline__ void attn_branch(const int MODE, Frame& F, f32x16* o, float& lsum, const bf16x8* qr, const bf16* Kg, const bf16* Vg, unsigned tiles, unsigned mymask,
                                            int t, int qb, float C1, float C2, LAS char* KV, LAS float* wsf, size_t ld) {
    const int r32 = F.lane & 31, hi = F.lane >> 5;
    float m = -1e30f; lsum = 0.f;
    unsigned rem = tiles; int cur = 0;
    unsigned ko[2], vo[2]; kv_src_offsets(F.tid, ld, ko, vo);
    { const int n = 31 - __builtin_clz(rem); kv_stage(Kg + (size_t)(64 * n) * ld, Vg + (size_t)(64 * n) * ld, ko, vo, KV, F.wave); }
    VM_WAIT(); __syncthreads();
    while (rem) {
        const int n = 31 - __builtin_clz(rem); rem &= ~(1u << n);
        LAS char* Kl = KV + cur * 32768; LAS char* Vl = Kl + 16384;
        if (rem) { const int n2 = 31 - __builtin_clz(rem); kv_stage(Kg + (size_t)(64 * n2) * ld, Vg + (size_t)(64 * n2) * ld, ko, vo, KV + (cur ^ 1) * 32768, F.wave); }
        f32x16 p0, p1; qkt(p0, p1, Kl, qr, r32, hi);
        float alpha;
        if (MODE == 2) { int dist0 = t - 31 - 1024 * n - 64 * hi; asm volatile("" : "+v"(dist0)); sm_tile_cmp(p0, p1, dist0, C1, C2, m, lsum, alpha); }
        else {
            int dist0 = t - 64 * n - 4 * hi; asm volatile("" : "+v"(dist0));
            const bool rowsel = ((mymask >> n) & 1u) != 0u;
            const bool masked = (n == qb) || (MODE == 1 && n == qb - 8);
            if (masked) { if (MODE == 1) sm_tile<1>(p0, p1, dist0, rowsel, C1, C2, m, lsum, alpha); else sm_tile<0>(p0, p1, dist0, rowsel, C1, C2, m, lsum, alpha); }
            else sm_tile_fast(p0, p1, rowsel ? -C2 * (float)dist0 : -1e30f, C1, C2, m, lsum, alpha);
        }
        o_rescale(o, alpha, wsf, r32, hi);
        bf16x8 pa0, pa1, pa2, pa3; p_to_frag(p0, p1, pa0, pa1, pa2, pa3);
        pv_d0(o, (int)(uintptr_t)Vl + v_rd_base(F.lane), pa0, pa1, pa2, pa3);
        VM_WAIT(); __syncthreads();
        cur ^= 1;
    }
}
__device__ __forceinline__ void nsa_attn_item(Frame& F, int l, int item) {
    const int qb = 31 - (item >> 4), rest = item & 15, b = rest >> 2, g = (rest >> 1) & 1, hh = rest & 1, q0 = 64 * qb;
    const int r32 = F.lane & 31, hi = F.lane >> 5;
    const int hg = 8 * g + 4 * hh + (F.wave >> 1), qh = F.wave & 1, t = q0 + 32 * qh + r32;
    const size_t row = (size_t)b * SEQ + t;
    const float slope = exp2f(-0.5f * (float)(hg + 1)), C1 = SM_SCALE * LOG2E, C2 = slope * LOG2E;
    LAS char* KV = (LAS char*)F.lds; LAS float* wsf = (LAS float*)(F.lds + 69632) + F.wave * 64;
    const bf16* P = ws_bf(F, WS_P);
    bf16x8 qr[8];
#pragma unroll
    for (int d0 = 0; d0 < 8; ++d0) qr[d0] = *(const GAS bf16x8*)(P + row * NPAD + PC_Q + hg * 128 + 16 * d0 + 8 * hi);
    const unsigned* SEL = (const unsigned*)(F.ws + WS_SEL) + (size_t)(b * 2 + g) * SEQ;
    const unsigned mymask = SEL[t];
    unsigned uni = SEL[q0 + F.lane];
#pragma unroll
    for (int o_ = 1; o_ < 64; o_ <<= 1) uni |= __shfl_xor(uni, o_);
    uni = __builtin_amdgcn_readfirstlane(uni);
    const unsigned upto = (qb == 31) ? 0xffffffffu : ((2u << qb) - 1u);
    LAS unsigned* stash = (LAS unsigned*)(F.lds + 71680) + F.tid;
    const int nlo = qb > 8 ? qb - 8 : 0;
#pragma unroll
    for (int br = 0; br < 3; ++br) {
        const int mode = (br == 0) ? 2 : (br == 1 ? 0 : 1);
        const bf16* Kg = (br == 0) ? ws_bf(F, WS_KCMP) + (size_t)(b * 2 + g) * 128 * 128 : P + (size_t)b * SEQ * NPAD + (br == 1 ? PC_KVS : PC_KVW) + g * 128;
        const bf16* Vg = (br == 0) ? ws_bf(F, WS_VCMP) + (size_t)(b * 2 + g) * 128 * 128 : Kg + 256;
        const size_t ld = (br == 0) ? 128 : NPAD;
        const unsigned tiles = (br == 0) ? ((4 * qb + 3) > 64 ? 3u : 1u) : (br == 1 ? (uni & upto) : (upto & ~((1u << nlo) - 1u)));
        f32x16 o[4] = {};
        float lsum, rs[16];
        attn_branch(mode, F, o, lsum, qr, Kg, Vg, tiles, (br == 1) ? mymask : 0xffffffffu, t, qb, C1, C2, KV, wsf, ld);
        const float gt = sigm(bf2f(P[row * NPAD + PC_GL + hg * 3 + br]));
        row_bcast16(lsum > 0.f ? gt / lsum : 0.f, rs, wsf + 32, r32, hi);
        if (br == 0) {
#pragma unroll
            for (int d0 = 0; d0 < 4; ++d0)
#pragma unroll
                for (int r = 0; r < 16; r += 2) stash[(d0 * 8 + (r >> 1)) * 512] = cvtpk(o[d0][r] * rs[r], o[d0][r + 1] * rs[r + 1]);
        } else if (br == 1) {
#pragma unroll
            for (int d0 = 0; d0 < 4; ++d0)
#pragma unroll
                for (int r = 0; r < 16; r += 2) { const unsigned sw = stash[(d0 * 8 + (r >> 1)) * 512];
                    stash[(d0 * 8 + (r >> 1)) * 512] = cvtpk(bflo(sw) + o[d0][r] * rs[r], bfhi(sw) + o[d0][r + 1] * rs[r + 1]); }
        } else {
            LAS bf16* Yl = (LAS bf16*)(F.lds + F.wave * 8704);
#pragma unroll
            for (int d0 = 0; d0 < 4; ++d0)
#pragma unroll
                for (int r = 0; r < 16; ++r) { const unsigned sw = stash[(d0 * 8 + (r >> 1)) * 512];
                    const float v = ((r & 1) ? bfhi(sw) : bflo(sw)) + o[d0][r] * rs[r];
                    Yl[(koff(r) + 4 * hi) * 136 + 32 * d0 + r32] = (bf16)f2bf(v); }
            LDS_WAIT(); asm volatile("" ::: "memory");
            const int yr = F.lane >> 1, yh = (F.lane & 1) * 64;
            const size_t orow = (size_t)b * SEQ + q0 + 32 * qh + yr;
            const bf16* gp = P + orow * NPAD + PC_NSAG + hg * 128 + yh;
            bf16* yp = ws_bf(F, WS_YCAT) + orow * DM + 1024 + hg * 128 + yh;
#pragma unroll
            for (int i2 = 0; i2 < 8; ++i2) { const v4u w = *(const LAS v4u*)(Yl + yr * 136 + yh + 8 * i2); const v4u gq = *(const GAS v4u*)(gp + 8 * i2);
                v4u y; y.x = pk2(bflo(w.x) * silu(bflo(gq.x)), bfhi(w.x) * silu(bfhi(gq.x))); y.y = pk2(bflo(w.y) * silu(bflo(gq.y)), bfhi(w.y) * silu(bfhi(gq.y)));
                y.z = pk2(bflo(w.z) * silu(bflo(gq.z)), bfhi(w.z) * silu(bfhi(gq.z))); y.w = pk2(bflo(w.w) * silu(bflo(gq.w)), bfhi(w.w) * silu(bfhi(gq.w)));
                *(GAS v4u*)(yp + 8 * i2) = y; }
        }
    }
    __syncthreads();
}

#ifndef PROBE_DUP
#define PROBE_DUP -1
#endif
#ifndef MK_SPLIT
#define MK_SPLIT 0
#endif
constexpr int N_PHASES = 2 + 6 * DEPTH;
struct Args { const float* in[23]; float* out; unsigned char* ws; int ph_lo, ph_hi; };
__global__ void __launch_bounds__(NWAVES * 64, 2) hymba_fwd(Args args) {
    extern __shared__ __attribute__((aligned(16))) unsigned char lds[];
    Frame F;
    F.lds = (LAS unsigned char*)lds;
    F.MISC = (volatile LAS unsigned*)(F.lds + MISC_OFF);
    F.tid = threadIdx.x; F.lane = F.tid & 63; F.wave = __builtin_amdgcn_readfirstlane(F.tid >> 6);
    F.G = gridDim.x; { const int bx = blockIdx.x; F.vcu = (F.G % 8 == 0) ? (bx % 8) * (F.G / 8) + bx / 8 : bx; }
    F.ws = args.ws; F.out = args.out; F.ctl = (gu32*)(args.ws + WS_CTL);
    F.in = args.in;
    for (int u = F.tid; u < (LDS_BYTES - LDSCTL_OFF) / 4; u += NWAVES * 64) ((LAS unsigned*)(F.lds + LDSCTL_OFF))[u] = 0u;
    __syncthreads();
#if MK_SPLIT
#define GRID_BAR() do { } while (0)
#else
    XcdBarrier bar = xcd_barrier_post((unsigned*)(F.ctl + CW_BAR), F.MISC + 8);
#define GRID_BAR() xcd_barrier(bar)
#endif
#if MK_SPLIT
    const int lo = args.ph_lo, hi_ = args.ph_hi;
#define IN(k) (lo <= (k) && (k) < hi_)
#define BOTH(k) (IN(k) && IN((k) + 1))
#else
#define IN(k) true
#define BOTH(k) ((k) + 1 < N_PHASES)
#endif

    if (IN(0)) { launder(F); p0_prologue(F);
#if PROBE_DUP == 0
            launder(F); __syncthreads(); p0_prologue(F);
#endif
        if (BOTH(0)) GRID_BAR(); }
    if (IN(1)) { launder(F); p1_u0(F); if (BOTH(1)) GRID_BAR(); }
    for (int l = 0; l < DEPTH; ++l) {
        const int pb = 2 + 6 * l;
        if (IN(pb + 0)) { launder(F);
            pg8::Gemm g{ws_bf(F, WS_U), ws_bf(F, WS_WIN) + (size_t)l * NPAD * DM, MROWS, NPAD, DM}; pg8::StaticOrder S; S.init(MROWS, NPAD, F.G, (int)blockIdx.x);
            pg8::EpiBf16 E{ws_bf(F, WS_P), NPAD};
            pg8::gemm_phase<pg8::EpiBf16, pg8::StaticOrder, true, true>(F.lds, g, S, E);
#if PROBE_DUP == 1
            launder(F); __syncthreads(); pg8::gemm_phase<pg8::EpiBf16, pg8::StaticOrder, true, true>(F.lds, g, S, E);
#endif
            if (BOTH(pb + 0)) GRID_BAR();
        }
        if (IN(pb + 1)) { launder(F);
            for (int it = F.vcu; it < 128; it += F.G) cmp_item(F, l, it);
            launder(F);
            for (int it = F.vcu; it < 1024; it += F.G) hg1_item(F, l, it);
            launder(F);
            for (int it = F.vcu; it < 1024; it += F.G) rg_item<1>(F, l, it);
#if PROBE_DUP == 2
            launder(F); for (int it = F.vcu; it < 128; it += F.G) cmp_item(F, l, it); launder(F); for (int it = F.vcu; it < 1024; it += F.G) hg1_item(F, l, it); launder(F); for (int it = F.vcu; it < 1024; it += F.G) rg_item<1>(F, l, it);
#endif
            if (BOTH(pb + 1)) GRID_BAR();
        }
        if (IN(pb + 2)) { launder(F);
            for (int it = F.vcu; it < 256; it += F.G) nsa_cmp_item(F, l, it);
#if PROBE_DUP == 3
            launder(F); for (int it = F.vcu; it < 256; it += F.G) nsa_cmp_item(F, l, it);
#endif
            launder(F);
            hg_pass2(F);
            launder(F);
            rg_pass2(F);
            if (BOTH(pb + 2)) GRID_BAR();
        }
        if (IN(pb + 3)) { launder(F);
            for (;;) { const int it = q_next(F, l * 4 + 0); if (it >= 512) break; nsa_attn_item(F, l, it); }
#if PROBE_DUP == 4
            launder(F); for (;;) { const int it = q_next(F, 8 + l * 4 + 0); if (it >= 512) break; nsa_attn_item(F, l, it); }
#endif
            launder(F);
            for (;;) { const int it = q_next(F, l * 4 + 1); if (it >= 1024) break; hg3_item(F, l, it); }
            launder(F);
            for (;;) { const int it = q_next(F, l * 4 + 2); if (it >= 1024) break; rg_item<3>(F, l, it); }
#if PROBE_DUP == 5
            launder(F); for (;;) { const int it = q_next(F, 8 + l * 4 + 1); if (it >= 1024) break; hg3_item(F, l, it); } launder(F); for (;;) { const int it = q_next(F, 8 + l * 4 + 2); if (it >= 1024) break; rg_item<3>(F, l, it); }
#endif
            if (BOTH(pb + 3)) GRID_BAR();
        }
        if (IN(pb + 4)) { launder(F);
            pg8::Gemm g{ws_bf(F, WS_YCAT), ws_bf(F, WS_WOUT) + (size_t)l * DM * DM, MROWS, DM, DM}; pg8::StaticOrder S; S.init(MROWS, DM, F.G, (int)blockIdx.x);
            pg8::EpiResid E{l == 0 ? F.in[0] : ws_f(F, WS_XRES), ws_f(F, WS_V), ws_f(F, WS_MOD) + (size_t)l * 4 * 12288 + 2 * DM, 12288, SEQ, DM, ALPHA};
            pg8::gemm_phase<pg8::EpiResid, pg8::StaticOrder, true, true>(F.lds, g, S, E);
#if PROBE_DUP == 6
            launder(F); __syncthreads(); pg8::gemm_phase<pg8::EpiResid, pg8::StaticOrder, true, true>(F.lds, g, S, E);
#endif
            if (BOTH(pb + 4)) GRID_BAR();
        }
        if (IN(pb + 5)) { launder(F);
            ln_phase(F, l, (l == DEPTH - 1) ? F.out : ws_f(F, WS_XRES), l != DEPTH - 1);
#if PROBE_DUP == 7
            launder(F); ln_phase(F, l, (l == DEPTH - 1) ? F.out : ws_f(F, WS_XRES), l != DEPTH - 1);
#endif
            if (BOTH(pb + 5)) GRID_BAR();
        }
    }
#undef IN
#undef BOTH
}

extern "C" void kernel_launch(void* const* d_in, const int* in_sizes, int n_in, void* d_out, int out_size, void* d_ws, size_t ws_size, hipStream_t stream) {
    static int grid = 0;
    if (grid == 0) {
        if (n_in != 23 || in_sizes[0] != MROWS * DM || out_size != MROWS * DM || ws_size < WS_END) {
            fprintf(stderr, "kernel_launch: shape/workspace mismatch: n_in %d in0 %d out %d ws %zu (need %zu)\n", n_in, n_in > 0 ? in_sizes[0] : -1, out_size, ws_size, (size_t)WS_END); grid = -1; return; }
        int dev = 0, cus = 0, per_cu = 0;
        if (hipGetDevice(&dev) != hipSuccess || hipDeviceGetAttribute(&cus, hipDeviceAttributeMultiprocessorCount, dev) != hipSuccess) { fprintf(stderr, "kernel_launch: device query failed\n"); grid = -1; return; }
        if (hipFuncSetAttribute((const void*)hymba_fwd, hipFuncAttributeMaxDynamicSharedMemorySize, LDS_BYTES) != hipSuccess) { fprintf(stderr, "kernel_launch: hipFuncSetAttribute failed\n"); grid = -1; return; }
        if (hipOccupancyMaxActiveBlocksPerMultiprocessor(&per_cu, (const void*)hymba_fwd, NWAVES * 64, LDS_BYTES) != hipSuccess || per_cu < 1)
            fprintf(stderr, "kernel_launch: note: occupancy query reports %d workgroups per CU\n", per_cu);
        (void)hipGetLastError();
        grid = cus;
    }
    if (grid < 0) return;
    if (hipMemsetAsync((char*)d_ws + WS_CTL, 0, CTL_ZERO_BYTES, stream) != hipSuccess) { fprintf(stderr, "kernel_launch: memset failed\n"); return; }
    Args a{};
    for (int i = 0; i < 23; ++i) a.in[i] = (const float*)d_in[i];
    a.out = (float*)d_out; a.ws = (unsigned char*)d_ws;
#if MK_SPLIT
    for (int ph = 0; ph < N_PHASES; ++ph) { a.ph_lo = ph; a.ph_hi = ph + 1;
        hipLaunchKernelGGL(hymba_fwd, dim3(grid), dim3(NWAVES * 64), LDS_BYTES, stream, a); }
#else
    a.ph_lo = 0; a.ph_hi = N_PHASES;
    hipLaunchKernelGGL(hymba_fwd, dim3(grid), dim3(NWAVES * 64), LDS_BYTES, stream, a);
#endif
    const hipError_t le = hipPeekAtLastError();
    if (le != hipSuccess) fprintf(stderr, "kernel_launch: launch failed: %s\n", hipGetErrorName(le));
}
```

Before: 3.614 ms.

## Restructure RG-LRU and HGRN2 passes: lane-per-timestep scans, stored gates, dynamic queues

The RG-LRU first pass now computes the conv with one lane per timestep and vectorized 16-channel loads. It stores per-step decay and input terms to a global buffer so the third pass becomes a cheap elementwise recurrence (rg_pass3) instead of recomputing the conv and GEMM. HGRN2 items replace LDS partial-sum prefix scans with wave shuffle scans and write gated outputs through LDS for coalesced stores. Phase-1 loops switch from static striding to atomic work queues, and laundering is rebuilt from saved root pointers. The extra global traffic for the stored a/bx tensors, and the shuffle-heavy scans, are the main risks.

```diff
diff --git a/kernel.hip b/kernel.hip
--- a/kernel.hip
+++ b/kernel.hip
@@ -345,10 +345,11 @@
 __device__ __forceinline__ int launder_u(int v) { asm volatile("" : "+v"(v)); return __builtin_amdgcn_readfirstlane(v); }
 template <class T> __device__ __forceinline__ T* launder_p(T* p) { const unsigned long long a = (unsigned long long)p;
     const unsigned lo = (unsigned)launder_u((int)(unsigned)a), hi = (unsigned)launder_u((int)(unsigned)(a >> 32)); return (T*)(((unsigned long long)hi << 32) | lo); }
-__device__ __forceinline__ void launder(Frame& F) {
-    F.ws = launder_p(F.ws); F.out = launder_p(F.out); F.ctl = (gu32*)launder_p((unsigned*)F.ctl);
-    F.G = launder_u(F.G); F.vcu = launder_u(F.vcu);
-    { const unsigned lb = (unsigned)launder_u((int)(unsigned)(uintptr_t)F.lds); F.lds = (LAS unsigned char*)(uintptr_t)lb; F.MISC = (volatile LAS unsigned*)(F.lds + MISC_OFF); }
+struct Roots { unsigned char* ws; float* out; LAS unsigned char* lds; };
+__device__ __forceinline__ void launder_from(Frame& F, const Roots& R) {
+    F.ws = launder_p(R.ws); F.out = launder_p(R.out); F.ctl = (gu32*)(F.ws + WS_CTL);
+    F.G = launder_u((int)gridDim.x); { const int bx = launder_u((int)blockIdx.x); F.vcu = (F.G % 8 == 0) ? (bx % 8) * (F.G / 8) + bx / 8 : bx; }
+    { const unsigned lb = (unsigned)launder_u((int)(unsigned)(uintptr_t)R.lds); F.lds = (LAS unsigned char*)(uintptr_t)lb; F.MISC = (volatile LAS unsigned*)(F.lds + MISC_OFF); }
     { int t = threadIdx.x; asm volatile("" : "+v"(t)); F.tid = t; F.lane = t & 63; F.wave = __builtin_amdgcn_readfirstlane(t >> 6); }
 }
 
@@ -492,26 +493,47 @@
 __device__ __forceinline__ f32x4 mfma16(bf16x8 a, bf16x8 b, f32x4 c) { return __builtin_amdgcn_mfma_f32_16x16x32_bf16(a, b, c, 0, 0, 0); }
 __device__ __forceinline__ bf16x8 as_bf16x8(v4u w) { return __builtin_bit_cast(bf16x8, w); }
 
-template <int PASS>
-__device__ __forceinline__ void rg_item(Frame& F, int l, int item) {
+typedef float f32x2v __attribute__((ext_vector_type(2)));
+__device__ __forceinline__ void load16(const bf16* p, float (&x)[16]) {
+    const v4u a = *(const GAS v4u*)p, b = *(const GAS v4u*)(p + 8);
+    x[0] = bflo(a.x); x[1] = bfhi(a.x); x[2] = bflo(a.y); x[3] = bfhi(a.y); x[4] = bflo(a.z); x[5] = bfhi(a.z); x[6] = bflo(a.w); x[7] = bfhi(a.w);
+    x[8] = bflo(b.x); x[9] = bfhi(b.x); x[10] = bflo(b.y); x[11] = bfhi(b.y); x[12] = bflo(b.z); x[13] = bfhi(b.z); x[14] = bflo(b.w); x[15] = bfhi(b.w);
+}
+__device__ __forceinline__ void store16_lds(LAS bf16* p, const float (&x)[16]) {
+    *(LAS v4u*)p = (v4u){pk2(x[0], x[1]), pk2(x[2], x[3]), pk2(x[4], x[5]), pk2(x[6], x[7])};
+    *(LAS v4u*)(p + 8) = (v4u){pk2(x[8], x[9]), pk2(x[10], x[11]), pk2(x[12], x[13]), pk2(x[14], x[15])};
+}
+__device__ __forceinline__ void lane_scan16(float (&x)[16], int lane) {
+#pragma unroll
+    for (int d = 1; d < 64; d <<= 1) {
+#pragma unroll
+        for (int e = 0; e < 16; ++e) { const float y = __shfl_up(x[e], d); if (lane >= d) x[e] += y; } }
+}
+
+__device__ __forceinline__ void rg1_item(Frame& F, int l, int item) {
     const int n = item & 7, c = (item >> 3) & 31, b = item >> 8;
-    LAS float* xcf = (LAS float*)(F.lds);
-    LAS bf16*  xcb = (LAS bf16*)(F.lds + 32768);
-    LAS float* aL  = (LAS float*)(F.lds + 50176);
-    LAS float* bxL = (LAS float*)(F.lds + 82944);
-    LAS float* qs  = (LAS float*)(F.lds + 115712);
+    LAS bf16*  xcb = (LAS bf16*)(F.lds);
+    LAS float* aL  = (LAS float*)(F.lds + 17408);
+    LAS float* bxL = (LAS float*)(F.lds + 51200);
+    LAS float* qs  = (LAS float*)(F.lds + 84992);
     const bf16* P = ws_bf(F, WS_P);
-    const int d = F.tid & 127, tq = F.tid >> 7, ch = n * 128 + d;
     const size_t rowbase = (size_t)b * SEQ + 64 * c;
     {
-        const float w0 = F.in[5][(l * 4 + 0) * 1024 + ch], w1 = F.in[5][(l * 4 + 1) * 1024 + ch], w2 = F.in[5][(l * 4 + 2) * 1024 + ch],
-                    w3 = F.in[5][(l * 4 + 3) * 1024 + ch], cb = F.in[6][l * 1024 + ch];
-        float xv[19];
-#pragma unroll
-        for (int i = 0; i < 19; ++i) { const int tl = 64 * c + 16 * tq - 3 + i; xv[i] = (tl >= 0) ? bf2f(P[((size_t)b * SEQ + tl) * NPAD + PC_RGX + ch]) : 0.f; }
-#pragma unroll
-        for (int i = 0; i < 16; ++i) { const float y = cb + w0 * xv[i] + w1 * xv[i + 1] + w2 * xv[i + 2] + w3 * xv[i + 3]; const int t = 16 * tq + i;
-            xcf[t * 128 + d] = y; xcb[t * 136 + d] = (bf16)f2bf(y); }
+        const int t = F.lane, ch0 = n * 128 + 16 * F.wave;
+        float acc[16];
+        const float* cw = F.in[5] + (size_t)l * 4 * 1024 + ch0; const float* cbp = F.in[6] + (size_t)l * 1024 + ch0;
+#pragma unroll
+        for (int e = 0; e < 16; ++e) acc[e] = cbp[e];
+#pragma unroll
+        for (int j = 0; j < 4; ++j) { const int tl = 64 * c + t - 3 + j;
+            float xv[16];
+            if (tl >= 0) load16(P + ((size_t)b * SEQ + tl) * NPAD + PC_RGX + ch0, xv);
+            else {
+#pragma unroll
+                for (int e = 0; e < 16; ++e) xv[e] = 0.f; }
+#pragma unroll
+            for (int e = 0; e < 16; ++e) acc[e] = fmaf(cw[j * 1024 + e], xv[e], acc[e]); }
+        store16_lds(xcb + t * 136 + 16 * F.wave, acc);
     }
     __syncthreads();
     {
@@ -533,31 +555,24 @@
         for (int r = 0; r < 16; ++r) { const int t = 32 * rt + crow(r, hi);
             const float rg = sigm(ga[r] + ba_), ig = sigm(gx[r] + bx_);
             const float la = -sp8 * rg; const float a = __expf(la); float mult = sqrtf(-expm1f(2.0f * la)); if (c == 0 && t == 0) mult = 1.0f;
-            aL[t * 128 + e] = a; bxL[t * 128 + e] = mult * ig * xcf[t * 128 + e]; }
+            aL[t * 132 + e] = a; bxL[t * 132 + e] = mult * ig * bf2f(xcb[t * 136 + e]); }
     }
     __syncthreads();
     {
-        float av[16], bv[16];
-#pragma unroll
-        for (int i = 0; i < 16; ++i) { av[i] = aL[(16 * tq + i) * 128 + d]; bv[i] = bxL[(16 * tq + i) * 128 + d]; }
+        const int d = F.tid & 127, tq = F.tid >> 7, ch = n * 128 + d;
         float Ap = 1.0f, H = 0.f;
 #pragma unroll
-        for (int i = 0; i < 16; ++i) { H = av[i] * H + bv[i]; Ap *= av[i]; }
+        for (int i = 0; i < 16; ++i) { const float av = aL[(16 * tq + i) * 132 + d], bv = bxL[(16 * tq + i) * 132 + d]; H = av * H + bv; Ap *= av; }
         qs[(tq * 128 + d) * 2 + 0] = Ap; qs[(tq * 128 + d) * 2 + 1] = H;
+        { const int tr = F.tid >> 3, cc = (F.tid & 7) * 16;
+          float* Ag = ws_f(F, WS_OACC) + (rowbase + tr) * D_RG + n * 128 + cc; float* Bg = ws_f(F, WS_OACC) + (size_t)MROWS * D_RG + (rowbase + tr) * D_RG + n * 128 + cc;
+#pragma unroll
+          for (int q4 = 0; q4 < 4; ++q4) { *(GAS f32x4*)(Ag + 4 * q4) = *(const LAS f32x4*)(aL + tr * 132 + cc + 4 * q4); *(GAS f32x4*)(Bg + 4 * q4) = *(const LAS f32x4*)(bxL + tr * 132 + cc + 4 * q4); } }
         __syncthreads();
-        float hin = 0.f, atot = 1.0f;
-        if (PASS == 3) hin = ws_f(F, WS_RGC)[(size_t)(b * 32 + c) * 1024 + ch];
-        for (int q = 0; q < tq; ++q) { const float aq = qs[(q * 128 + d) * 2], hq = qs[(q * 128 + d) * 2 + 1]; hin = aq * hin + hq; atot *= aq; }
-        if (PASS == 1) {
-            if (tq == 3) { ws_f(F, WS_RGSA)[(size_t)(b * 32 + c) * 1024 + ch] = atot * Ap; ws_f(F, WS_RGSH)[(size_t)(b * 32 + c) * 1024 + ch] = Ap * hin + H; }
-        } else {
-            bf16* Y = ws_bf(F, WS_YCAT);
-            float h = hin;
-#pragma unroll
-            for (int i = 0; i < 16; ++i) { h = av[i] * h + bv[i]; const size_t row = rowbase + 16 * tq + i;
-                const float gt = bf2f(P[row * NPAD + PC_RGG + ch]);
-                Y[row * DM + ch] = (bf16)f2bf(h * silu(gt)); }
-        }
+        if (tq == 3) { float hin = 0.f, atot = 1.0f;
+#pragma unroll
+            for (int q = 0; q < 3; ++q) { const float aq = qs[(q * 128 + d) * 2], hq = qs[(q * 128 + d) * 2 + 1]; hin = aq * hin + hq; atot *= aq; }
+            ws_f(F, WS_RGSA)[(size_t)(b * 32 + c) * 1024 + ch] = atot * Ap; ws_f(F, WS_RGSH)[(size_t)(b * 32 + c) * 1024 + ch] = Ap * hin + H; }
     }
     __syncthreads();
 }
@@ -568,45 +583,61 @@
 #pragma unroll 8
         for (int c = 0; c < 32; ++c) { const size_t idx = (size_t)(b * 32 + c) * 1024 + ch; C[idx] = h; h = A[idx] * h + Hh[idx]; } }
 }
+__device__ __forceinline__ void rg_pass3(Frame& F) {
+    const bf16* P = ws_bf(F, WS_P); bf16* Y = ws_bf(F, WS_YCAT);
+    const float* Ag = ws_f(F, WS_OACC); const float* Bg = Ag + (size_t)MROWS * D_RG; const float* C = ws_f(F, WS_RGC);
+    for (int g = F.vcu * NWAVES * 64 + F.tid; g < BATCH * 32 * (D_RG / 2); g += F.G * NWAVES * 64) {
+        const int cp = g & 511, bc = g >> 9, b = bc >> 5, c = bc & 31, ch = 2 * cp;
+        const size_t row0 = (size_t)b * SEQ + 64 * c;
+        float h0 = C[(size_t)bc * 1024 + ch], h1 = C[(size_t)bc * 1024 + ch + 1];
+#pragma unroll 8
+        for (int t = 0; t < 64; ++t) { const size_t row = row0 + t;
+            const f32x2v a2 = *(const GAS f32x2v*)(Ag + row * D_RG + ch), b2 = *(const GAS f32x2v*)(Bg + row * D_RG + ch);
+            const unsigned gw_ = *(const GAS unsigned*)(P + row * NPAD + PC_RGG + ch);
+            h0 = a2.x * h0 + b2.x; h1 = a2.y * h1 + b2.y;
+            *(GAS unsigned*)(Y + row * DM + ch) = pk2(h0 * silu(bflo(gw_)), h1 * silu(bfhi(gw_))); }
+    }
+}
 
 __device__ __forceinline__ float hg_lower_bound(const Frame& F, int l, int ch) {
     if (l == 0) return 0.f;
     return 1.0f / (1.0f + __expf(F.in[18][ch] - F.in[18][1024 + ch]));
 }
+__device__ __forceinline__ void hg_lower_bound16(const Frame& F, int l, int ch0, float (&lb)[16]) {
+    if (l == 0) {
+#pragma unroll
+        for (int e = 0; e < 16; ++e) lb[e] = 0.f;
+    } else {
+#pragma unroll
+        for (int q = 0; q < 4; ++q) { const f32x4 h0 = *(const GAS f32x4*)(F.in[18] + ch0 + 4 * q), h1 = *(const GAS f32x4*)(F.in[18] + 1024 + ch0 + 4 * q);
+#pragma unroll
+            for (int e = 0; e < 4; ++e) lb[4 * q + e] = 1.0f / (1.0f + __expf(h0[e] - h1[e])); }
+    }
+}
 __device__ __forceinline__ void hg_fk(float z, float lb, int l, float& lf, float& kk) {
     if (l == 0) { lf = fminf(z, 0.f) - log1pf(__expf(-fabsf(z))); kk = sigm(-z); }
     else { const float sg = sigm(z); lf = __logf(lb + (1.0f - lb) * sg); kk = (1.0f - lb) * sigm(-z); }
 }
 __device__ __forceinline__ void hg1_item(Frame& F, int l, int item) {
     const int c = item & 31, bh = item >> 5, b = bh >> 3, h = bh & 7;
-    LAS float* part = (LAS float*)(F.lds);
-    LAS bf16* kdT = (LAS bf16*)(F.lds + 2048);
-    LAS bf16* vT  = (LAS bf16*)(F.lds + 2048 + 18432);
+    LAS bf16* kdT = (LAS bf16*)(F.lds);
+    LAS bf16* vT  = (LAS bf16*)(F.lds + 18432);
     const bf16* P = ws_bf(F, WS_P);
-    const int k = F.tid & 127, tq = F.tid >> 7, ch = h * 128 + k;
-    const size_t row0 = (size_t)b * SEQ + 64 * c + 16 * tq;
-    const float lb = hg_lower_bound(F, l, ch);
-    float lf[16], kk[16]; float ps = 0.f;
-#pragma unroll
-    for (int i = 0; i < 16; ++i) { const float z = bf2f(P[(row0 + i) * NPAD + PC_HGF + ch]); hg_fk(z, lb, l, lf[i], kk[i]); ps += lf[i]; }
-    part[tq * 128 + k] = ps;
-    unsigned vv[8];
-#pragma unroll
-    for (int i = 0; i < 8; ++i) { const unsigned lo = P[(row0 + 2 * i) * NPAD + PC_HGI + ch], hi2 = P[(row0 + 2 * i + 1) * NPAD + PC_HGI + ch]; vv[i] = lo | (hi2 << 16); }
-    *(LAS v4u*)(vT + k * 72 + 16 * tq) = (v4u){vv[0], vv[1], vv[2], vv[3]};
-    *(LAS v4u*)(vT + k * 72 + 16 * tq + 8) = (v4u){vv[4], vv[5], vv[6], vv[7]};
-    __syncthreads();
-    {
-        float off = 0.f, tot = 0.f;
-#pragma unroll
-        for (int q = 0; q < 4; ++q) { const float pq = part[q * 128 + k]; tot += pq; if (q < tq) off += pq; }
-        float run = off; unsigned w[8];
-#pragma unroll
-        for (int i = 0; i < 8; ++i) { run += lf[2 * i]; const float k0 = kk[2 * i] * __expf(tot - run); run += lf[2 * i + 1]; const float k1 = kk[2 * i + 1] * __expf(tot - run); w[i] = pk2(k0, k1); }
-        *(LAS v4u*)(kdT + k * 72 + 16 * tq) = (v4u){w[0], w[1], w[2], w[3]};
-        *(LAS v4u*)(kdT + k * 72 + 16 * tq + 8) = (v4u){w[4], w[5], w[6], w[7]};
-        if (tq == 0) ws_f(F, WS_HDEC)[(size_t)item * 128 + k] = __expf(tot);
-    }
+    const int t = F.lane, k0 = 16 * F.wave, ch0 = h * 128 + k0;
+    const size_t row = (size_t)b * SEQ + 64 * c + t;
+    float bcum[16], kk[16];
+    {   float z[16], lb[16]; load16(P + row * NPAD + PC_HGF + ch0, z); hg_lower_bound16(F, l, ch0, lb);
+#pragma unroll
+        for (int e = 0; e < 16; ++e) hg_fk(z[e], lb[e], l, bcum[e], kk[e]); }
+    {   const v4u va = *(const GAS v4u*)(P + row * NPAD + PC_HGI + ch0), vb = *(const GAS v4u*)(P + row * NPAD + PC_HGI + ch0 + 8);
+        const unsigned vw[8] = {va.x, va.y, va.z, va.w, vb.x, vb.y, vb.z, vb.w};
+#pragma unroll
+        for (int e = 0; e < 16; ++e) vT[(k0 + e) * 72 + t] = (bf16)((e & 1) ? (vw[e >> 1] >> 16) : (vw[e >> 1] & 0xffffu)); }
+    lane_scan16(bcum, t);
+#pragma unroll
+    for (int e = 0; e < 16; ++e) { const float tot = __shfl(bcum[e], 63);
+        kdT[(k0 + e) * 72 + t] = (bf16)f2bf(kk[e] * __expf(tot - bcum[e]));
+        if (t == 63) ws_f(F, WS_HDEC)[(size_t)item * 128 + k0 + e] = __expf(tot); }
     __syncthreads();
     {
         const int vt = F.wave >> 1, kt0 = 2 * (F.wave & 1), r32 = F.lane & 31, hi = F.lane >> 5;
@@ -636,31 +667,43 @@
 }
 __device__ __forceinline__ void hg3_item(Frame& F, int l, int item) {
     const int c = item & 31, bh = item >> 5, b = bh >> 3, h = bh & 7;
-    LAS float* part = (LAS float*)(F.lds);
-    LAS bf16* qi   = (LAS bf16*)(F.lds + 2048);
-    LAS bf16* qd1  = (LAS bf16*)(F.lds + 19456);
-    LAS bf16* kd00 = (LAS bf16*)(F.lds + 28160);
-    LAS bf16* kd10 = (LAS bf16*)(F.lds + 36864);
-    LAS bf16* kd11 = (LAS bf16*)(F.lds + 45568);
-    LAS bf16* sT   = (LAS bf16*)(F.lds + 54272);
-    LAS bf16* vT   = (LAS bf16*)(F.lds + 89088);
-    LAS bf16* Abf  = (LAS bf16*)(F.lds + 107520);
-    LAS float* ssq = (LAS float*)(F.lds + 116736);
+    LAS bf16* qi   = (LAS bf16*)(F.lds);
+    LAS bf16* qd1  = (LAS bf16*)(F.lds + 17408);
+    LAS bf16* kd00 = (LAS bf16*)(F.lds + 26112);
+    LAS bf16* kd10 = (LAS bf16*)(F.lds + 34816);
+    LAS bf16* kd11 = (LAS bf16*)(F.lds + 43520);
+    LAS bf16* sT   = (LAS bf16*)(F.lds + 52224);
+    LAS bf16* vT   = (LAS bf16*)(F.lds + 87040);
+    LAS bf16* Abf  = (LAS bf16*)(F.lds + 105472);
+    LAS float* ssq = (LAS float*)(F.lds + 114688);
+    LAS bf16* Yt   = (LAS bf16*)(F.lds);
     const bf16* P = ws_bf(F, WS_P);
-    const int k = F.tid & 127, tq = F.tid >> 7, ch = h * 128 + k;
-    const size_t row0 = (size_t)b * SEQ + 64 * c + 16 * tq;
-    const float lb = hg_lower_bound(F, l, ch);
-    float lf[16], kk[16], qv[16]; float ps = 0.f;
-#pragma unroll
-    for (int i = 0; i < 16; ++i) { const float z = bf2f(P[(row0 + i) * NPAD + PC_HGF + ch]); hg_fk(z, lb, l, lf[i], kk[i]); ps += lf[i];
-        qv[i] = silu(bf2f(P[(row0 + i) * NPAD + PC_HGQ + ch])); }
-    part[tq * 128 + k] = ps;
+    const size_t rowbase = (size_t)b * SEQ + 64 * c;
     {
-        unsigned vv[8];
-#pragma unroll
-        for (int i = 0; i < 8; ++i) { const unsigned lo = P[(row0 + 2 * i) * NPAD + PC_HGI + ch], hi2 = P[(row0 + 2 * i + 1) * NPAD + PC_HGI + ch]; vv[i] = lo | (hi2 << 16); }
-        *(LAS v4u*)(vT + k * 72 + 16 * tq) = (v4u){vv[0], vv[1], vv[2], vv[3]};
-        *(LAS v4u*)(vT + k * 72 + 16 * tq + 8) = (v4u){vv[4], vv[5], vv[6], vv[7]};
+        const int t = F.lane, k0 = 16 * F.wave, ch0 = h * 128 + k0;
+        const size_t row = rowbase + t;
+        float bcum[16], kk[16], qv[16];
+        {   float z[16], lb[16]; load16(P + row * NPAD + PC_HGF + ch0, z); hg_lower_bound16(F, l, ch0, lb);
+#pragma unroll
+            for (int e = 0; e < 16; ++e) hg_fk(z[e], lb[e], l, bcum[e], kk[e]); }
+        {   load16(P + row * NPAD + PC_HGQ + ch0, qv);
+#pragma unroll
+            for (int e = 0; e < 16; ++e) qv[e] = silu(qv[e]); }
+        {   const v4u va = *(const GAS v4u*)(P + row * NPAD + PC_HGI + ch0), vb = *(const GAS v4u*)(P + row * NPAD + PC_HGI + ch0 + 8);
+            const unsigned vw[8] = {va.x, va.y, va.z, va.w, vb.x, vb.y, vb.z, vb.w};
+#pragma unroll
+            for (int e = 0; e < 16; ++e) vT[(k0 + e) * 72 + t] = (bf16)((e & 1) ? (vw[e >> 1] >> 16) : (vw[e >> 1] & 0xffffu)); }
+        lane_scan16(bcum, t);
+        float x0[16], x1[16], x2[16];
+        const bool lo = t < 32;
+#pragma unroll
+        for (int e = 0; e < 16; ++e) { const float bref1 = __shfl(bcum[e], 31), run = bcum[e];
+            x0[e] = qv[e] * __expf(run);
+            x1[e] = lo ? kk[e] * __expf(-run) : qv[e] * __expf(run - bref1);
+            x2[e] = kk[e] * __expf(bref1 - run); }
+        store16_lds(qi + t * 136 + k0, x0);
+        store16_lds((lo ? kd00 + t * 136 : qd1 + (t - 32) * 136) + k0, x1);
+        store16_lds((lo ? kd10 + t * 136 : kd11 + (t - 32) * 136) + k0, x2);
     }
     {
         const int v = F.tid >> 2, k0 = (F.tid & 3) * 32;
@@ -668,19 +711,6 @@
 #pragma unroll
         for (int j = 0; j < 4; ++j) { const f32x4 x0 = src[2 * j], x1 = src[2 * j + 1];
             *(LAS v4u*)(sT + v * 136 + k0 + 8 * j) = (v4u){pk2(x0[0], x0[1]), pk2(x0[2], x0[3]), pk2(x1[0], x1[1]), pk2(x1[2], x1[3])}; }
-    }
-    __syncthreads();
-    {
-        float off = 0.f;
-#pragma unroll
-        for (int q = 0; q < 4; ++q) { const float pq = part[q * 128 + k]; if (q < tq) off += pq; }
-        const float bref1 = part[k] + part[128 + k];
-        float run = off;
-#pragma unroll
-        for (int i = 0; i < 16; ++i) { run += lf[i]; const int t = 16 * tq + i;
-            qi[t * 136 + k] = (bf16)f2bf(qv[i] * __expf(run));
-            if (tq < 2) { kd00[t * 136 + k] = (bf16)f2bf(kk[i] * __expf(-run)); kd10[t * 136 + k] = (bf16)f2bf(kk[i] * __expf(bref1 - run)); }
-            else { qd1[(t - 32) * 136 + k] = (bf16)f2bf(qv[i] * __expf(run - bref1)); kd11[(t - 32) * 136 + k] = (bf16)f2bf(kk[i] * __expf(bref1 - run)); } }
     }
     __syncthreads();
     const int r32 = F.lane & 31, hi = F.lane >> 5;
@@ -711,14 +741,21 @@
             if (r32 == 0) ssq[(32 * I + crow(r, hi)) * 4 + vt] = ss; }
         __syncthreads();
         const int v = 32 * vt + r32; const float ng = F.in[19][l * 128 + v];
-        bf16* Y = ws_bf(F, WS_YCAT);
 #pragma unroll
         for (int r = 0; r < 16; ++r) { const int t = 32 * I + crow(r, hi);
             const float tot = (ssq[t * 4] + ssq[t * 4 + 1]) + (ssq[t * 4 + 2] + ssq[t * 4 + 3]);
             const float rs = 1.0f / sqrtf(tot * (1.0f / 128.0f) + RMS_EPS);
-            const size_t row = (size_t)b * SEQ + 64 * c + t;
-            const float gt = silu(bf2f(P[row * NPAD + PC_HGG + h * 128 + v]));
-            Y[row * DM + 3072 + h * 128 + v] = (bf16)f2bf(o[r] * rs * ng * gt); }
+            Yt[t * 136 + v] = (bf16)f2bf(o[r] * rs * ng); }
+    }
+    __syncthreads();
+    {
+        const int t = F.tid >> 3, cc = (F.tid & 7) * 16; const size_t row = rowbase + t;
+        const bf16* gp = P + row * NPAD + PC_HGG + h * 128 + cc; bf16* yp = ws_bf(F, WS_YCAT) + row * DM + 3072 + h * 128 + cc;
+#pragma unroll
+        for (int q2 = 0; q2 < 2; ++q2) { const v4u w = *(const LAS v4u*)(Yt + t * 136 + cc + 8 * q2); const v4u gq = *(const GAS v4u*)(gp + 8 * q2);
+            v4u y; y.x = pk2(bflo(w.x) * silu(bflo(gq.x)), bfhi(w.x) * silu(bfhi(gq.x))); y.y = pk2(bflo(w.y) * silu(bflo(gq.y)), bfhi(w.y) * silu(bfhi(gq.y)));
+            y.z = pk2(bflo(w.z) * silu(bflo(gq.z)), bfhi(w.z) * silu(bfhi(gq.z))); y.w = pk2(bflo(w.w) * silu(bflo(gq.w)), bfhi(w.w) * silu(bfhi(gq.w)));
+            *(GAS v4u*)(yp + 8 * q2) = y; }
     }
     __syncthreads();
 }
@@ -1100,13 +1137,14 @@
     F.G = gridDim.x; { const int bx = blockIdx.x; F.vcu = (F.G % 8 == 0) ? (bx % 8) * (F.G / 8) + bx / 8 : bx; }
     F.ws = args.ws; F.out = args.out; F.ctl = (gu32*)(args.ws + WS_CTL);
     F.in = args.in;
+    const Roots RT{args.ws, args.out, (LAS unsigned char*)lds};
     for (int u = F.tid; u < (LDS_BYTES - LDSCTL_OFF) / 4; u += NWAVES * 64) ((LAS unsigned*)(F.lds + LDSCTL_OFF))[u] = 0u;
     __syncthreads();
 #if MK_SPLIT
 #define GRID_BAR() do { } while (0)
 #else
     XcdBarrier bar = xcd_barrier_post((unsigned*)(F.ctl + CW_BAR), F.MISC + 8);
-#define GRID_BAR() xcd_barrier(bar)
+#define GRID_BAR() do { XcdBarrier bl_ = bar; bl_.bar = launder_p(bl_.bar); bl_.x = (unsigned)launder_u((int)bl_.x); xcd_barrier(bl_); } while (0)
 #endif
 #if MK_SPLIT
     const int lo = args.ph_lo, hi_ = args.ph_hi;
@@ -1117,73 +1155,49 @@
 #define BOTH(k) ((k) + 1 < N_PHASES)
 #endif
 
-    if (IN(0)) { launder(F); p0_prologue(F);
-#if PROBE_DUP == 0
-            launder(F); __syncthreads(); p0_prologue(F);
-#endif
+    if (IN(0)) { launder_from(F, RT); p0_prologue(F);
         if (BOTH(0)) GRID_BAR(); }
-    if (IN(1)) { launder(F); p1_u0(F); if (BOTH(1)) GRID_BAR(); }
+    if (IN(1)) { launder_from(F, RT); p1_u0(F); if (BOTH(1)) GRID_BAR(); }
     for (int l = 0; l < DEPTH; ++l) {
         const int pb = 2 + 6 * l;
-        if (IN(pb + 0)) { launder(F);
+        if (IN(pb + 0)) { launder_from(F, RT);
             pg8::Gemm g{ws_bf(F, WS_U), ws_bf(F, WS_WIN) + (size_t)l * NPAD * DM, MROWS, NPAD, DM}; pg8::StaticOrder S; S.init(MROWS, NPAD, F.G, (int)blockIdx.x);
             pg8::EpiBf16 E{ws_bf(F, WS_P), NPAD};
             pg8::gemm_phase<pg8::EpiBf16, pg8::StaticOrder, true, true>(F.lds, g, S, E);
-#if PROBE_DUP == 1
-            launder(F); __syncthreads(); pg8::gemm_phase<pg8::EpiBf16, pg8::StaticOrder, true, true>(F.lds, g, S, E);
-#endif
             if (BOTH(pb + 0)) GRID_BAR();
         }
-        if (IN(pb + 1)) { launder(F);
-            for (int it = F.vcu; it < 128; it += F.G) cmp_item(F, l, it);
-            launder(F);
-            for (int it = F.vcu; it < 1024; it += F.G) hg1_item(F, l, it);
-            launder(F);
-            for (int it = F.vcu; it < 1024; it += F.G) rg_item<1>(F, l, it);
-#if PROBE_DUP == 2
-            launder(F); for (int it = F.vcu; it < 128; it += F.G) cmp_item(F, l, it); launder(F); for (int it = F.vcu; it < 1024; it += F.G) hg1_item(F, l, it); launder(F); for (int it = F.vcu; it < 1024; it += F.G) rg_item<1>(F, l, it);
-#endif
+        if (IN(pb + 1)) { launder_from(F, RT);
+            for (;;) { const int it = q_next(F, l * 8 + 3); if (it >= 128) break; cmp_item(F, l, it); }
+            launder_from(F, RT);
+            for (;;) { const int it = q_next(F, l * 8 + 4); if (it >= 1024) break; hg1_item(F, l, it); }
+            launder_from(F, RT);
+            for (;;) { const int it = q_next(F, l * 8 + 5); if (it >= 1024) break; rg1_item(F, l, it); }
             if (BOTH(pb + 1)) GRID_BAR();
         }
-        if (IN(pb + 2)) { launder(F);
+        if (IN(pb + 2)) { launder_from(F, RT);
             for (int it = F.vcu; it < 256; it += F.G) nsa_cmp_item(F, l, it);
-#if PROBE_DUP == 3
-            launder(F); for (int it = F.vcu; it < 256; it += F.G) nsa_cmp_item(F, l, it);
-#endif
-            launder(F);
+            launder_from(F, RT);
             hg_pass2(F);
-            launder(F);
+            launder_from(F, RT);
             rg_pass2(F);
             if (BOTH(pb + 2)) GRID_BAR();
         }
-        if (IN(pb + 3)) { launder(F);
-            for (;;) { const int it = q_next(F, l * 4 + 0); if (it >= 512) break; nsa_attn_item(F, l, it); }
-#if PROBE_DUP == 4
-            launder(F); for (;;) { const int it = q_next(F, 8 + l * 4 + 0); if (it >= 512) break; nsa_attn_item(F, l, it); }
-#endif
-            launder(F);
-            for (;;) { const int it = q_next(F, l * 4 + 1); if (it >= 1024) break; hg3_item(F, l, it); }
-            launder(F);
-            for (;;) { const int it = q_next(F, l * 4 + 2); if (it >= 1024) break; rg_item<3>(F, l, it); }
-#if PROBE_DUP == 5
-            launder(F); for (;;) { const int it = q_next(F, 8 + l * 4 + 1); if (it >= 1024) break; hg3_item(F, l, it); } launder(F); for (;;) { const int it = q_next(F, 8 + l * 4 + 2); if (it >= 1024) break; rg_item<3>(F, l, it); }
-#endif
+        if (IN(pb + 3)) { launder_from(F, RT);
+            for (;;) { const int it = q_next(F, l * 8 + 0); if (it >= 512) break; nsa_attn_item(F, l, it); }
+            launder_from(F, RT);
+            for (;;) { const int it = q_next(F, l * 8 + 1); if (it >= 1024) break; hg3_item(F, l, it); }
+            launder_from(F, RT);
+            rg_pass3(F);
             if (BOTH(pb + 3)) GRID_BAR();
         }
-        if (IN(pb + 4)) { launder(F);
+        if (IN(pb + 4)) { launder_from(F, RT);
             pg8::Gemm g{ws_bf(F, WS_YCAT), ws_bf(F, WS_WOUT) + (size_t)l * DM * DM, MROWS, DM, DM}; pg8::StaticOrder S; S.init(MROWS, DM, F.G, (int)blockIdx.x);
             pg8::EpiResid E{l == 0 ? F.in[0] : ws_f(F, WS_XRES), ws_f(F, WS_V), ws_f(F, WS_MOD) + (size_t)l * 4 * 12288 + 2 * DM, 12288, SEQ, DM, ALPHA};
             pg8::gemm_phase<pg8::EpiResid, pg8::StaticOrder, true, true>(F.lds, g, S, E);
-#if PROBE_DUP == 6
-            launder(F); __syncthreads(); pg8::gemm_phase<pg8::EpiResid, pg8::StaticOrder, true, true>(F.lds, g, S, E);
-#endif
             if (BOTH(pb + 4)) GRID_BAR();
         }
-        if (IN(pb + 5)) { launder(F);
+        if (IN(pb + 5)) { launder_from(F, RT);
             ln_phase(F, l, (l == DEPTH - 1) ? F.out : ws_f(F, WS_XRES), l != DEPTH - 1);
-#if PROBE_DUP == 7
-            launder(F); ln_phase(F, l, (l == DEPTH - 1) ? F.out : ws_f(F, WS_XRES), l != DEPTH - 1);
-#endif
             if (BOTH(pb + 5)) GRID_BAR();
         }
     }
```

New measurement: 3.344 ms. 7.5% less time.
